# Optimization experiments

Hardware: AMD Instinct MI355X
Metric: run time of the kernel (lower is better)

Reference implementation:

```python
"""Two layers of a hybrid diffusion / flow-matching backbone over latent tokens with a context prefix.

Each layer:
  (1) adaLN-modulated RMSNorm -> single combined input projection whose columns are partitioned into
      an HGRN2 head group (q, forward forget logits, backward forget logits, input, output gate), a
      Conformer convolution group (GLU halves) and two per-channel merge gates;
      branch A = bidirectional HGRN2 gated linear recurrence with state expansion (chunkwise form),
      branch B = Conformer convolution module (GLU -> depthwise conv 31 -> LayerNorm -> swish -> pointwise);
      merge = sigmoid(gate_A) * A + sigmoid(gate_B) * B, then one output projection; gated residual add.
  (2) adaLN-modulated RMSNorm -> ConvFFN (gated MLP with a 3x3 depthwise conv on the latent grid
      between up-projection and GELU); gated residual add.
Final RMSNorm. Context tokens share all weights, are modulated by c_ctx, and read only context;
latent HGRN2 scans start from the final context state of the same direction.

Inputs: x (BATCH, SEQ, D_MODEL), c (BATCH, D_MODEL), ctx (BATCH, CTX_LEN, D_MODEL), c_ctx (D_MODEL,),
        per-layer parameters stacked on a leading DEPTH axis.
Output: latent stream (BATCH, SEQ, D_MODEL).
"""
import jax, jax.numpy as jnp
from jax import lax
import numpy as np

D_MODEL = 1024
BATCH = 2
SEQ = 8192
DEPTH = 2

GRID_W = 64
CTX_LEN = 256
HG_HEAD_DIM = 128
HG_DIM = D_MODEL
HG_HEADS = HG_DIM // HG_HEAD_DIM
CHUNK = 64
CV_DIM = D_MODEL
CONV_K = 31
FFN_DIM = ((8 * D_MODEL // 3 + 255) // 256) * 256
FFN_K = 3
N_MOD = 6
EPS = 1e-6
G_MIN = 1e-6
SPLIT_SIZES = (HG_DIM, HG_DIM, HG_DIM, HG_DIM, HG_DIM, CV_DIM, CV_DIM, D_MODEL, D_MODEL)
P_TOTAL = 5 * HG_DIM + 2 * CV_DIM + 2 * D_MODEL


def rmsnorm(x, w):
    xf = x.astype(jnp.float32)
    y = xf * lax.rsqrt(jnp.mean(xf * xf, axis=-1, keepdims=True) + EPS)
    return (y * w.astype(jnp.float32)).astype(x.dtype)


def layernorm(x, w, b):
    xf = x.astype(jnp.float32)
    mu = jnp.mean(xf, axis=-1, keepdims=True)
    xc = xf - mu
    y = xc * lax.rsqrt(jnp.mean(xc * xc, axis=-1, keepdims=True) + EPS)
    return (y * w.astype(jnp.float32) + b.astype(jnp.float32)).astype(x.dtype)


def split_proj(p):
    return jnp.split(p, np.cumsum(SPLIT_SIZES)[:-1], axis=-1)


def heads(t):
    return t.reshape(t.shape[0], t.shape[1], HG_HEADS, HG_HEAD_DIM)


def dwconv1d(x, w, b):
    k = w.shape[0]
    y = lax.conv_general_dilated(x, w[:, None, :], window_strides=(1,), padding=[(k // 2, k // 2)],
                                 dimension_numbers=('NWC', 'WIO', 'NWC'), feature_group_count=x.shape[-1])
    return y + b


def dwconv2d(x, w, b):
    k = w.shape[0]
    y = lax.conv_general_dilated(x, w[:, :, None, :], window_strides=(1, 1),
                                 padding=[(k // 2, k // 2), (k // 2, k // 2)],
                                 dimension_numbers=('NHWC', 'HWIO', 'NHWC'), feature_group_count=x.shape[-1])
    return y + b


def gla_chunked(q, k, v, logf, s0):
    """S_t = diag(f_t) S_{t-1} + k_t v_t^T ; o_t = S_t^T q_t, chunkwise over CHUNK positions.
    q, k, logf: (B, L, H, DK); v: (B, L, H, DV); s0: (B, H, DK, DV). Returns o (B, L, H, DV), final state."""
    bsz, length, nh, _ = q.shape
    dv = v.shape[-1]
    n_chunks = length // CHUNK

    def to_chunks(t):
        return t.astype(jnp.float32).reshape(bsz, n_chunks, CHUNK, nh, t.shape[-1]).transpose(1, 0, 3, 2, 4)

    tril = jnp.tril(jnp.ones((CHUNK, CHUNK), dtype=bool))[:, :, None]

    def step(state, inp):
        qc, kc, vc, fc = inp
        b = jnp.cumsum(fc, axis=2)
        o_inter = jnp.einsum('bhtd,bhde->bhte', qc * jnp.exp(b), state)
        rel = b[:, :, :, None, :] - b[:, :, None, :, :]
        decay = jnp.where(tril, jnp.exp(jnp.minimum(rel, 0.0)), 0.0)
        scores = jnp.einsum('bhtd,bhsd,bhtsd->bhts', qc, kc, decay)
        o = o_inter + jnp.einsum('bhts,bhse->bhte', scores, vc)
        b_end = b[:, :, -1]
        new_state = jnp.exp(b_end)[..., None] * state + jnp.einsum(
            'bhsd,bhse->bhde', kc * jnp.exp(jnp.minimum(b_end[:, :, None, :] - b, 0.0)), vc)
        return new_state, o

    s_fin, o = lax.scan(step, s0.astype(jnp.float32),
                        (to_chunks(q), to_chunks(k), to_chunks(v), to_chunks(logf)))
    o = o.transpose(1, 0, 3, 2, 4).reshape(bsz, length, nh, dv)
    return o, s_fin


def hgrn2_gates(f_logit, lb):
    f = f_logit.astype(jnp.float32)
    lb = lb.astype(jnp.float32)
    g = lb + (1.0 - lb) * jax.nn.sigmoid(f)
    log_g = jnp.log(jnp.clip(g, G_MIN, 1.0))
    k = (1.0 - lb) * jax.nn.sigmoid(-f)
    return k, log_g


def hgrn2_bidir(q, i, f_fwd, f_bwd, lb_fwd, lb_bwd, s_fwd, s_bwd):
    q, i = heads(q), heads(i)
    k_f, lg_f = hgrn2_gates(heads(f_fwd), lb_fwd.reshape(HG_HEADS, HG_HEAD_DIM))
    k_b, lg_b = hgrn2_gates(heads(f_bwd), lb_bwd.reshape(HG_HEADS, HG_HEAD_DIM))
    o_f, sf = gla_chunked(q, k_f, i, lg_f, s_fwd)
    flip = lambda t: jnp.flip(t, axis=1)
    o_b, sb = gla_chunked(flip(q), flip(k_b), flip(i), flip(lg_b), s_bwd)
    return o_f + flip(o_b), sf, sb


def mixer_merge(o_hg, g, cv_a, cv_b, gate_hg, gate_cv, gn_w, w_hg_out, dw_w, dw_b, ln_w, ln_b, w_cv_out, w_out):
    bsz, length = g.shape[:2]
    o = rmsnorm(o_hg.astype(g.dtype), gn_w) * jax.nn.silu(heads(g))
    y_hg = o.reshape(bsz, length, HG_DIM) @ w_hg_out
    u = cv_a * jax.nn.sigmoid(cv_b)
    u = jax.nn.silu(layernorm(dwconv1d(u, dw_w, dw_b), ln_w, ln_b))
    y_cv = u @ w_cv_out
    y = jax.nn.sigmoid(gate_hg) * y_hg + jax.nn.sigmoid(gate_cv) * y_cv
    return y @ w_out


def conv_ffn(h, w_up, dw_w, dw_b, w_down):
    u, v = jnp.split(h @ w_up, 2, axis=-1)
    u = dwconv2d(u, dw_w, dw_b)
    return (jax.nn.gelu(u, approximate=False) * v) @ w_down


def setup_inputs(seed: int = 0) -> dict:
    key = jax.random.key(seed)
    ks = jax.random.split(key, 23)
    nrm = lambda k, shape, s: s * jax.random.normal(k, shape, jnp.float32)
    return {
        'x': nrm(ks[0], (BATCH, SEQ, D_MODEL), 1.0),
        'c': nrm(ks[1], (BATCH, D_MODEL), 1.0),
        'ctx': nrm(ks[2], (BATCH, CTX_LEN, D_MODEL), 1.0),
        'c_ctx': nrm(ks[3], (D_MODEL,), 1.0),
        'w_mod': nrm(ks[4], (DEPTH, D_MODEL, N_MOD * D_MODEL), 0.5 * D_MODEL ** -0.5),
        'b_mod': nrm(ks[5], (DEPTH, N_MOD * D_MODEL), 0.01),
        'norm1_w': 1.0 + nrm(ks[6], (DEPTH, D_MODEL), 0.02),
        'w_in': nrm(ks[7], (DEPTH, D_MODEL, P_TOTAL), D_MODEL ** -0.5),
        'hg_lb_logits': nrm(ks[8], (2, DEPTH, HG_DIM), 0.5),
        'hg_gnorm_w': 1.0 + nrm(ks[9], (DEPTH, HG_HEAD_DIM), 0.02),
        'w_hg_out': nrm(ks[10], (DEPTH, HG_DIM, D_MODEL), HG_DIM ** -0.5),
        'cv_dw_w': nrm(ks[11], (DEPTH, CONV_K, CV_DIM), CONV_K ** -0.5),
        'cv_dw_b': nrm(ks[12], (DEPTH, CV_DIM), 0.01),
        'cv_ln_w': 1.0 + nrm(ks[13], (DEPTH, CV_DIM), 0.02),
        'cv_ln_b': nrm(ks[14], (DEPTH, CV_DIM), 0.01),
        'w_cv_out': nrm(ks[15], (DEPTH, CV_DIM, D_MODEL), CV_DIM ** -0.5),
        'w_out': nrm(ks[16], (DEPTH, D_MODEL, D_MODEL), D_MODEL ** -0.5),
        'norm2_w': 1.0 + nrm(ks[17], (DEPTH, D_MODEL), 0.02),
        'w_up': nrm(ks[18], (DEPTH, D_MODEL, 2 * FFN_DIM), D_MODEL ** -0.5),
        'ffn_dw_w': nrm(ks[19], (DEPTH, FFN_K, FFN_K, FFN_DIM), 1.0 / FFN_K),
        'ffn_dw_b': nrm(ks[20], (DEPTH, FFN_DIM), 0.01),
        'w_down': nrm(ks[21], (DEPTH, FFN_DIM, D_MODEL), FFN_DIM ** -0.5),
        'final_norm_w': 1.0 + nrm(ks[22], (D_MODEL,), 0.02),
    }


def reference(x, c, ctx, c_ctx, w_mod, b_mod, norm1_w, w_in, hg_lb_logits, hg_gnorm_w, w_hg_out,
              cv_dw_w, cv_dw_b, cv_ln_w, cv_ln_b, w_cv_out, w_out, norm2_w, w_up, ffn_dw_w, ffn_dw_b,
              w_down, final_norm_w):
    bsz, length, _ = x.shape
    rows = length // GRID_W
    lb_sm = jax.nn.softmax(hg_lb_logits.astype(jnp.float32), axis=1)
    lbs = jnp.cumsum(lb_sm, axis=1) - lb_sm[:, :1]
    cx = ctx
    zero_state = jnp.zeros((bsz, HG_HEADS, HG_HEAD_DIM, HG_HEAD_DIM), jnp.float32)
    for l in range(DEPTH):
        mod = (jax.nn.silu(c) @ w_mod[l] + b_mod[l])[:, None, :]
        mod_c = jax.nn.silu(c_ctx) @ w_mod[l] + b_mod[l]
        sh1, sc1, gt1, sh2, sc2, gt2 = jnp.split(mod, N_MOD, axis=-1)
        csh1, csc1, cgt1, csh2, csc2, cgt2 = jnp.split(mod_c, N_MOD, axis=-1)

        h = rmsnorm(x, norm1_w[l]) * (1 + sc1) + sh1
        hc = rmsnorm(cx, norm1_w[l]) * (1 + csc1) + csh1
        pq, pff, pfb, pi, pg, pa, pb, pgh, pgc = split_proj(h @ w_in[l])
        cq, cff, cfb, ci, cg, ca, cb, cgh, cgc = split_proj(hc @ w_in[l])
        o_ctx, s_f, s_b = hgrn2_bidir(cq, ci, cff, cfb, lbs[0, l], lbs[1, l], zero_state, zero_state)
        o_lat, _, _ = hgrn2_bidir(pq, pi, pff, pfb, lbs[0, l], lbs[1, l], s_f, s_b)
        layer_w = (hg_gnorm_w[l], w_hg_out[l], cv_dw_w[l], cv_dw_b[l], cv_ln_w[l], cv_ln_b[l], w_cv_out[l], w_out[l])
        x = x + gt1 * mixer_merge(o_lat, pg, pa, pb, pgh, pgc, *layer_w)

        h2 = (rmsnorm(x, norm2_w[l]) * (1 + sc2) + sh2).reshape(bsz, rows, GRID_W, D_MODEL)
        x = x + gt2 * conv_ffn(h2, w_up[l], ffn_dw_w[l], ffn_dw_b[l], w_down[l]).reshape(bsz, length, D_MODEL)

        if l < DEPTH - 1:
            cx = cx + cgt1 * mixer_merge(o_ctx, cg, ca, cb, cgh, cgc, *layer_w)
            hc2 = (rmsnorm(cx, norm2_w[l]) * (1 + csc2) + csh2)[:, None]
            cx = cx + cgt2 * conv_ffn(hc2, w_up[l], ffn_dw_w[l], ffn_dw_b[l], w_down[l])[:, 0]
    return rmsnorm(x, final_norm_w)
```

## Files before the change

kernel.hip:

```cpp
#include <hip/hip_runtime.h>
#include <cstdio>
#include <cstdint>

#ifndef MK_N_LAUNCHES
#define MK_N_LAUNCHES 1
#endif

#define LAS __attribute__((address_space(3)))
#define GAS __attribute__((address_space(1)))
typedef unsigned short bf16_t;
typedef short bf16x8 __attribute__((ext_vector_type(8)));
typedef float f32x4 __attribute__((ext_vector_type(4)));
typedef float f32x2 __attribute__((ext_vector_type(2)));
typedef float f32x16 __attribute__((ext_vector_type(16)));
typedef unsigned u32x4 __attribute__((ext_vector_type(4)));
typedef unsigned u32x2 __attribute__((ext_vector_type(2)));
typedef GAS unsigned gu32;

constexpr int D = 1024, BATCH = 2, SEQ = 8192, CTXL = 256, DEPTH = 2;
constexpr int ML = BATCH * SEQ, MC = BATCH * CTXL, MT = ML + MC;
constexpr int PIN = 9216, FFN = 2816, NUP = 2 * FFN, NH = 8, HD = 128, NMOD = 6 * D;
constexpr int GRIDW = 64, CONVK = 31;
constexpr float EPS = 1e-6f, GMIN = 1e-6f;
constexpr int NWAVES = 8, NTHR = 512;

constexpr size_t MiB = 1u << 20;
constexpr size_t RB = (size_t)MT * D * 2;
constexpr size_t WS_CTL = 0, CTL_ZERO_BYTES = 128 * 1024;
constexpr size_t WS_MODP = 1 * MiB;
constexpr size_t WS_MOD = WS_MODP + (size_t)2 * 16 * 3 * NMOD * 4;
constexpr size_t WS_BIASIN = WS_MOD + (size_t)2 * 3 * NMOD * 4;
constexpr size_t WS_BIASUP = WS_BIASIN + (size_t)2 * 3 * PIN * 4;
constexpr size_t WS_BIASP = WS_BIASUP + (size_t)2 * 3 * NUP * 4;
constexpr size_t WS_BIASP2 = WS_BIASP + (size_t)16 * 3 * PIN * 4;
constexpr size_t WS_SSQ = WS_BIASP2 + (size_t)16 * 3 * NUP * 4;
constexpr size_t WS_DV = WS_SSQ + (size_t)MT * 16 * 4;
constexpr size_t WS_CX = WS_DV + (size_t)1056 * 128 * 4;
constexpr size_t WS_SMALL_END = WS_CX + (size_t)MC * D * 4;
static_assert(WS_SMALL_END <= 11 * MiB, "small region");
constexpr size_t WS_W = 11 * MiB;
constexpr size_t WO_IN = 0, WO_HG = (size_t)PIN * D * 2, WO_CV = WO_HG + (size_t)D * D * 2, WO_OUT = WO_CV + (size_t)D * D * 2,
                 WO_UP = WO_OUT + (size_t)D * D * 2, WO_DOWN = WO_UP + (size_t)NUP * D * 2, WO_END = WO_DOWN + (size_t)D * FFN * 2;
static_assert(WO_END <= 41 * MiB, "weights");
constexpr size_t WS_XB = 52 * MiB;
constexpr size_t WS_BIG = 85 * MiB;
constexpr size_t WS_QV = WS_BIG;
constexpr size_t WS_S2 = WS_BIG + 2 * RB;
constexpr size_t WS_S3 = WS_BIG + 3 * RB;
constexpr size_t WS_ST = WS_BIG + 4 * RB;
constexpr size_t WS_UV = WS_BIG;
constexpr size_t WS_END = WS_BIG + 6 * RB;
static_assert(WS_END + 16 * 65536 <= 288 * MiB && (size_t)MT * NUP * 2 <= 6 * RB, "ws map");

constexpr int CW_BAR = 4096;
constexpr int CW_CNT_MOD = 8192;
constexpr int CW_CNT_IN = 8192 + 64;
constexpr int CW_CNT_UP = CW_CNT_IN + 2 * 288;
constexpr int CW_SPLIT = 20480;
constexpr int CW_FIN = 16384;

constexpr int RING_BYTES = 131072;
constexpr int LDSCTL_OFF = RING_BYTES + 8192;
constexpr int LDS_BYTES = 147456;

typedef __bf16 bf16x2_t __attribute__((ext_vector_type(2)));
__device__ __forceinline__ unsigned pk2(float lo, float hi) { const f32x2 v = {lo, hi}; const bf16x2_t b = __builtin_convertvector(v, bf16x2_t); return __builtin_bit_cast(unsigned, b); }
__device__ __forceinline__ unsigned f2bf(float f) { return pk2(f, f) & 0xffffu; }
__device__ __forceinline__ float bf2f(unsigned b) { return __builtin_bit_cast(float, (b & 0xffffu) << 16); }
__device__ __forceinline__ float bflo(unsigned w) { return __builtin_bit_cast(float, w << 16); }
__device__ __forceinline__ float bfhi(unsigned w) { return __builtin_bit_cast(float, w & 0xffff0000u); }
__device__ __forceinline__ unsigned pkh2(float lo, float hi) { _Float16 a = (_Float16)lo, b = (_Float16)hi; return (unsigned)__builtin_bit_cast(unsigned short, a) | ((unsigned)__builtin_bit_cast(unsigned short, b) << 16); }
__device__ __forceinline__ float sigmoidf_(float x) { return __builtin_amdgcn_rcpf(1.0f + __builtin_amdgcn_exp2f(x * -1.4426950408889634f)); }
__device__ __forceinline__ float siluf_(float x) { return x * sigmoidf_(x); }
__device__ __forceinline__ float rsqrtf_(float x) { return __builtin_amdgcn_rsqf(x); }
__device__ __forceinline__ float wave_sum(float v) {
#pragma unroll
    for (int o = 1; o < 64; o <<= 1) v += __shfl_xor(v, o);
    return v;
}
__device__ __forceinline__ f32x2 gelu_pk(f32x2 v) {
    const f32x2 av = __builtin_elementwise_abs(v), d = av * 0.2316418882f + 1.0f;
    f32x2 t; t.x = __builtin_amdgcn_rcpf(d.x); t.y = __builtin_amdgcn_rcpf(d.y);
    f32x2 q = t * 0.5307027145f + (-0.7265760135f); q = q * t + 0.7107068705f; q = q * t + (-0.142248368f); q = q * t + 0.127414796f; q = q * t;
    const f32x2 s = (v * v) * (-0.72134752044f);
    f32x2 e; e.x = __builtin_amdgcn_exp2f(s.x); e.y = __builtin_amdgcn_exp2f(s.y);
    const f32x2 m = v * (q * e), r = v - m;
    f32x2 o; o.x = v.x < 0.f ? m.x : r.x; o.y = v.y < 0.f ? m.y : r.y; return o;
}
#define LDS_WAIT() asm volatile("s_waitcnt lgkmcnt(0)" ::: "memory")
#define VM_WAIT() asm volatile("s_waitcnt vmcnt(0)" ::: "memory")
#define RLX_AGENT __ATOMIC_RELAXED, __HIP_MEMORY_SCOPE_AGENT

namespace pg8 {
constexpr int BM = 256, BK = 64, HALF = 128, HTB = HALF * BK * 2, STAGE_BYTES = 8 * HTB, NXCD = 8, WGM = 6;
__host__ __device__ __forceinline__ int lds_byte(int r, int c) { const int st = (r >> 4) * 2 + (c >> 5), rr = r & 15, cc = c & 31, ob = rr * 64 + cc * 2; return st * 1024 + (ob ^ (((ob >> 9) & 1) << 5)); }
__host__ __device__ __forceinline__ void stage_rc(int b, int& R, int& C) { const int st = b / 1024, sb = b % 1024, swz = sb ^ (((sb >> 9) & 1) << 5); R = (st >> 1) * 16 + swz / 64; C = (st & 1) * 32 + (swz % 64) / 2; }
__host__ __device__ __forceinline__ int perm32(int rho) { const int n = rho >> 4, i = rho & 15; return 8 * (i >> 2) + 4 * n + (i & 3); }
struct Unit { int pm, pn; };
struct Gemm { const bf16_t* A; const bf16_t* Bt; int M, N, K, lda; };
struct StaticOrder {
    int nM, nN, nwg, G, c;
    __device__ void init(int M, int N, int G_, int c_) { nM = M / BM; nN = N / BM; nwg = nM * nN; G = G_; c = c_; }
    __device__ bool next(int i, Unit& u) const {
        const long L = (long)i * G + c; if (L >= nwg) return false;
        int wgid = (int)L; { const int q = nwg / NXCD, r = nwg % NXCD, xcd = wgid % NXCD, off = wgid / NXCD; wgid = (xcd < r ? xcd * (q + 1) : r * (q + 1) + (xcd - r) * q) + off; }
        const int nig = WGM * nN, gid = wgid / nig, fm = gid * WGM, gsz = (nM - fm) < WGM ? (nM - fm) : WGM;
        u.pm = fm + ((wgid % nig) % gsz); u.pn = (wgid % nig) / gsz; return true;
    }
};
template <class Epi>
__device__ __forceinline__ void gemm_phase(LAS unsigned char* lds, const int tid, const Gemm g, const StaticOrder& S, const Epi& E) {
    const int wid = __builtin_amdgcn_readfirstlane(tid >> 6), lane = tid & 63, wr = wid >> 2, wc = wid & 3, fr = lane & 15, fq = lane >> 4;
    const int K = g.K, nt = K / BK, lda = g.lda;
    unsigned voffA[2], voffB[2];
#pragma unroll
    for (int i = 0; i < 2; ++i) { int R, C; stage_rc(tid * 16 + i * 8192, R, C); const int Rb = (R & ~31) + perm32(R & 31);
        voffA[i] = (unsigned)(R * lda + C) * 2u; voffB[i] = (unsigned)(Rb * K + C) * 2u; }
    const size_t kstep = (size_t)(BK * 2);
    const size_t hstepA = (size_t)HALF * lda * 2, hstepB = (size_t)HALF * K * 2;
    const size_t tstepA = 2 * hstepA, tstepB = 2 * hstepB;
    const unsigned ldsw = (unsigned)wid * 1024u;
    const int aoff = lds_byte(wr * 64 + fr, fq * 8), boff = lds_byte(wc * 32 + fr, fq * 8);
#define PG8_SA(b, h) (((b) * 2 + (h)) * HTB)
#define PG8_SB(b, h) ((4 + (b) * 2 + (h)) * HTB)
#define PG8_STAGE(bufoff, gbase, voff) do { _Pragma("unroll") for (int _i = 0; _i < 2; ++_i) \
        __builtin_amdgcn_global_load_lds((const unsigned*)((const char*)(gbase) + (voff)[_i]), (LAS unsigned*)(lds + (bufoff) + ldsw + _i * 8192), 16, 0, 0); } while (0)
#define PG8_LDA(dst, b, h) do { _Pragma("unroll") for (int m = 0; m < 4; ++m) _Pragma("unroll") for (int k = 0; k < 2; ++k) dst[m][k] = *(const LAS bf16x8*)(lds + PG8_SA(b, h) + aoff + m * 2048 + k * 1024); } while (0)
#define PG8_LDB(dst, b, h) do { _Pragma("unroll") for (int n = 0; n < 2; ++n) _Pragma("unroll") for (int k = 0; k < 2; ++k) dst[n][k] = *(const LAS bf16x8*)(lds + PG8_SB(b, h) + boff + n * 2048 + k * 1024); } while (0)
#define PG8_MMA(ai, bj, At, Bt) do { __builtin_amdgcn_s_setprio(1); _Pragma("unroll") for (int m = 0; m < 4; ++m) _Pragma("unroll") for (int n = 0; n < 2; ++n) _Pragma("unroll") for (int k = 0; k < 2; ++k) \
        acc[ai][bj][m][n] = __builtin_amdgcn_mfma_f32_16x16x32_bf16(Bt[n][k], At[m][k], acc[ai][bj][m][n], 0, 0, 0); __builtin_amdgcn_s_setprio(0); } while (0)
#define PG8_WAIT_V(n) asm volatile("s_waitcnt vmcnt(" #n ")" ::: "memory")
#define PG8_WAIT_L(n) asm volatile("s_waitcnt lgkmcnt(" #n ")" ::: "memory")
#define PG8_BAR __builtin_amdgcn_s_barrier()
#define PG8_SCHED __builtin_amdgcn_sched_barrier(0)
    Unit cur, nxt; int ui = 0;
    if (!S.next(0, cur)) return;
    f32x4 acc[2][2][4][2];
#pragma unroll
    for (int a = 0; a < 2; ++a)
#pragma unroll
        for (int b = 0; b < 2; ++b)
#pragma unroll
            for (int m = 0; m < 4; ++m)
#pragma unroll
                for (int n = 0; n < 2; ++n) acc[a][b][m][n] = (f32x4){0.f, 0.f, 0.f, 0.f};
    bf16x8 At[4][2], B0[2][2], B1[2][2];
    const char* cA = (const char*)g.A + (size_t)cur.pm * tstepA; const char* cB = (const char*)g.Bt + (size_t)cur.pn * tstepB;
    PG8_STAGE(PG8_SB(0, 0), cB, voffB); PG8_STAGE(PG8_SB(0, 1), cB + hstepB, voffB); PG8_STAGE(PG8_SA(0, 0), cA, voffA); PG8_STAGE(PG8_SA(0, 1), cA + hstepA, voffA);
    if (wr == 1) PG8_BAR;
    PG8_WAIT_V(2); PG8_BAR;
    PG8_STAGE(PG8_SB(1, 0), cB + kstep, voffB); PG8_STAGE(PG8_SA(1, 0), cA + kstep, voffA); PG8_STAGE(PG8_SB(1, 1), cB + hstepB + kstep, voffB);
    PG8_WAIT_V(6); PG8_BAR;
    for (;;) {
        const bool has_next = S.next(ui + 1, nxt);
        const char* nA = has_next ? (const char*)g.A + (size_t)nxt.pm * tstepA : cA; const char* nB = has_next ? (const char*)g.Bt + (size_t)nxt.pn * tstepB : cB;
        for (int t = 0; t < nt; t += 2) {
            const bool last = (t == nt - 2);
            const char* a1 = cA + (size_t)(t + 1) * kstep;
            const char* a2 = last ? nA : cA + (size_t)(t + 2) * kstep; const char* b2 = last ? nB : cB + (size_t)(t + 2) * kstep;
            const char* a3 = a2 + kstep; const char* b3 = b2 + kstep;
            PG8_LDB(B0, 0, 0); PG8_LDB(B1, 0, 1); PG8_SCHED; PG8_LDA(At, 0, 0); PG8_STAGE(PG8_SA(1, 1), a1 + hstepA, voffA);
            PG8_WAIT_V(8); PG8_WAIT_L(0); PG8_BAR; PG8_MMA(0, 0, At, B0); PG8_MMA(0, 1, At, B1); PG8_BAR; PG8_SCHED;
            PG8_LDA(At, 0, 1); PG8_STAGE(PG8_SB(0, 0), b2, voffB); PG8_STAGE(PG8_SB(0, 1), b2 + hstepB, voffB); PG8_STAGE(PG8_SA(0, 0), a2, voffA);
            PG8_WAIT_V(8); PG8_WAIT_L(0); PG8_BAR; PG8_MMA(1, 0, At, B0); PG8_MMA(1, 1, At, B1); PG8_BAR; PG8_SCHED;
            PG8_LDB(B0, 1, 0); PG8_LDB(B1, 1, 1); PG8_SCHED; PG8_LDA(At, 1, 0); PG8_STAGE(PG8_SA(0, 1), a2 + hstepA, voffA);
            PG8_WAIT_V(8); PG8_WAIT_L(0); PG8_BAR; PG8_MMA(0, 0, At, B0); PG8_MMA(0, 1, At, B1); PG8_BAR; PG8_SCHED;
            PG8_LDA(At, 1, 1); PG8_STAGE(PG8_SB(1, 0), b3, voffB); PG8_STAGE(PG8_SB(1, 1), b3 + hstepB, voffB); PG8_STAGE(PG8_SA(1, 0), a3, voffA);
            PG8_WAIT_V(8); PG8_WAIT_L(0); PG8_BAR; PG8_MMA(1, 0, At, B0); PG8_MMA(1, 1, At, B1); PG8_BAR; PG8_SCHED;
        }
        if (wr == 0) PG8_BAR;
        E(acc, cur, 0, wr, wc, fr, fq);
        if (!has_next) break;
#pragma unroll
        for (int a = 0; a < 2; ++a)
#pragma unroll
            for (int b = 0; b < 2; ++b)
#pragma unroll
                for (int m = 0; m < 4; ++m)
#pragma unroll
                    for (int n = 0; n < 2; ++n) acc[a][b][m][n] = (f32x4){0.f, 0.f, 0.f, 0.f};
        cur = nxt; cA = nA; cB = nB; ++ui;
        if (wr == 1) PG8_BAR;
    }
    PG8_WAIT_V(0);
    PG8_BAR;
#undef PG8_SA
#undef PG8_SB
#undef PG8_STAGE
#undef PG8_LDA
#undef PG8_LDB
#undef PG8_MMA
#undef PG8_WAIT_V
#undef PG8_WAIT_L
#undef PG8_BAR
#undef PG8_SCHED
}
template <class Epi>
__device__ __forceinline__ void gemm_sub(LAS unsigned char* lds, const int tid, const Gemm g, const Unit u, const int sub, const Epi& E) {
    const int wid = __builtin_amdgcn_readfirstlane(tid >> 6), lane = tid & 63, wr = wid >> 2, wc = wid & 3, fr = lane & 15, fq = lane >> 4;
    const int ro = (sub >> 2) * 128 + (sub & 3) * 16, K = g.K, nt = K / BK, lda = g.lda;
    constexpr int SBUF = 2 * HTB + 4096;
    unsigned voffB[2], voffA;
#pragma unroll
    for (int i = 0; i < 2; ++i) { int R, C; stage_rc(tid * 16 + i * 8192, R, C); const int Rb = (R & ~31) + perm32(R & 31); voffB[i] = (unsigned)(Rb * K + C) * 2u; }
    { int R, C; stage_rc((tid & 255) * 16, R, C); voffA = (unsigned)(((R & 15) + 64 * (R >> 4)) * lda + C) * 2u; }
    const char* cA = (const char*)g.A + (size_t)(u.pm * BM + ro) * lda * 2;
    const char* cB = (const char*)g.Bt + (size_t)u.pn * BM * K * 2;
    const size_t hstepB = (size_t)HALF * K * 2;
    const unsigned ldsw = (unsigned)wid * 1024u, ldswA = (unsigned)(wid & 3) * 1024u;
    const int aoff = lds_byte(wr * 16 + fr, fq * 8), boff = lds_byte(wc * 32 + fr, fq * 8);
#define PGS_STAGE(t_, b_) do { const char* gb_ = cB + (size_t)(t_) * (BK * 2); const char* ga_ = cA + (size_t)(t_) * (BK * 2); LAS unsigned char* lb_ = lds + (b_) * SBUF; \
        _Pragma("unroll") for (int h_ = 0; h_ < 2; ++h_) _Pragma("unroll") for (int i_ = 0; i_ < 2; ++i_) \
            __builtin_amdgcn_global_load_lds((const unsigned*)(gb_ + h_ * hstepB + voffB[i_]), (LAS unsigned*)(lb_ + h_ * HTB + ldsw + i_ * 8192), 16, 0, 0); \
        __builtin_amdgcn_global_load_lds((const unsigned*)(ga_ + voffA), (LAS unsigned*)(lb_ + 2 * HTB + ldswA), 16, 0, 0); } while (0)
    f32x4 acc[1][2][1][2];
#pragma unroll
    for (int bj = 0; bj < 2; ++bj)
#pragma unroll
        for (int n = 0; n < 2; ++n) acc[0][bj][0][n] = (f32x4){0.f, 0.f, 0.f, 0.f};
    __builtin_amdgcn_s_barrier();
    PGS_STAGE(0, 0); PGS_STAGE(1, 1);
    int bc = 0;
#pragma unroll 1
    for (int t = 0; t < nt; ++t) {
        if (t + 1 < nt) asm volatile("s_waitcnt vmcnt(5)" ::: "memory"); else asm volatile("s_waitcnt vmcnt(0)" ::: "memory");
        __builtin_amdgcn_s_barrier();
        if (t + 2 < nt) { const int bn = bc + 2 >= 3 ? bc - 1 : bc + 2; PGS_STAGE(t + 2, bn); }
        const LAS unsigned char* lb = lds + bc * SBUF;
        bf16x8 At[2], Bf[2][2][2];
#pragma unroll
        for (int k = 0; k < 2; ++k) At[k] = *(const LAS bf16x8*)(lb + 2 * HTB + aoff + k * 1024);
#pragma unroll
        for (int bj = 0; bj < 2; ++bj)
#pragma unroll
            for (int n = 0; n < 2; ++n)
#pragma unroll
                for (int k = 0; k < 2; ++k) Bf[bj][n][k] = *(const LAS bf16x8*)(lb + bj * HTB + boff + n * 2048 + k * 1024);
#pragma unroll
        for (int k = 0; k < 2; ++k)
#pragma unroll
            for (int bj = 0; bj < 2; ++bj)
#pragma unroll
                for (int n = 0; n < 2; ++n) acc[0][bj][0][n] = __builtin_amdgcn_mfma_f32_16x16x32_bf16(Bf[bj][n][k], At[k], acc[0][bj][0][n], 0, 0, 0);
        bc = bc + 1 == 3 ? 0 : bc + 1;
    }
#undef PGS_STAGE
    E(acc, u, ro, wr, wc, fr, fq);
}
}

#define XB_TMO      128
#define XB_XCNT(j)  (256  + 64 * (j))
#define XB_XSUB(j)  (1280 + 64 * (j))
#define XB_XGEN(j)  (2304 + 64 * (j))
#define XB_TOP      3328
#define XB_TOPGEN   3392
#define XCD_BAR_WORDS 3456
#define XB_SPIN_CAP (1u << 18)
__device__ __forceinline__ unsigned xb_ld(unsigned* p)              { return __hip_atomic_load(p, __ATOMIC_RELAXED, __HIP_MEMORY_SCOPE_AGENT); }
__device__ __forceinline__ unsigned xb_add(unsigned* p, unsigned v) { return __hip_atomic_fetch_add(p, v, __ATOMIC_RELAXED, __HIP_MEMORY_SCOPE_AGENT); }
__device__ __forceinline__ unsigned xb_xcc_id() { return (unsigned)__builtin_amdgcn_s_getreg((3 << 11) | 20) & 0xFu; }
#define XB_SPIN(cond, bar) do { unsigned _sp = 0; while (cond) { __builtin_amdgcn_s_sleep(1); \
    if ((++_sp & 255u) == 0u) { if (xb_ld(&(bar)[XB_TMO])) break; if (_sp > XB_SPIN_CAP) { atomicAdd(&(bar)[XB_TMO], 1u); break; } } } } while (0)
struct XcdBarrier { unsigned* bar; unsigned x; volatile LAS unsigned* st; };
__device__ __forceinline__ XcdBarrier xcd_barrier_post(unsigned* bar, volatile LAS unsigned* st, int tid) {
    XcdBarrier b; b.bar = bar; b.x = xb_xcc_id(); b.st = st;
    if (tid == 0) (void)xb_add(&bar[XB_XCNT(b.x)], 1u);
    return b;
}
__device__ __forceinline__ void xcd_barrier_complete(unsigned* bar, unsigned x, unsigned& nloc, unsigned& nx) {
    const unsigned G = gridDim.x * gridDim.y * gridDim.z;
    unsigned sum, cnt, mine, sp = 0u;
    for (;;) {
        sum = 0u; cnt = 0u; mine = 0u;
#pragma unroll
        for (unsigned j = 0; j < 16; ++j) { const unsigned c = xb_ld(&bar[XB_XCNT(j)]); sum += c; cnt += (c > 0u) ? 1u : 0u; mine = (j == x) ? c : mine; }
        if (sum == G) break;
        __builtin_amdgcn_s_sleep(1);
        if ((++sp & 255u) == 0u) { if (xb_ld(&bar[XB_TMO])) break; if (sp > XB_SPIN_CAP) { atomicAdd(&bar[XB_TMO], 1u); break; } }
    }
    nloc = mine > 0u ? mine : 1u; nx = cnt > 0u ? cnt : 1u;
}
__device__ __forceinline__ void xcd_barrier(const XcdBarrier& b, int tid) {
    asm volatile("s_waitcnt vmcnt(0)" ::: "memory");
    __syncthreads();
    if (tid == 0) {
        unsigned* bar = b.bar;
        __builtin_amdgcn_s_waitcnt(0);
        unsigned nloc = b.st[0], nx = b.st[1];
        if (nloc == 0u) { xcd_barrier_complete(bar, b.x, nloc, nx); b.st[0] = nloc; b.st[1] = nx; }
        const unsigned old = xb_add(&bar[XB_XSUB(b.x)], 1u);
        const unsigned gen = old / nloc;
        if (old + 1u == (gen + 1u) * nloc) {
            __builtin_amdgcn_fence(__ATOMIC_RELEASE, "agent");
            asm volatile("s_waitcnt vmcnt(0)" ::: "memory");
            const unsigned og = xb_add(&bar[XB_TOP], 1u);
            const unsigned tg = og / nx;
            if (og + 1u == (tg + 1u) * nx) xb_add(&bar[XB_TOPGEN], 1u);
            else XB_SPIN(xb_ld(&bar[XB_TOPGEN]) == tg, bar);
            __builtin_amdgcn_fence(__ATOMIC_ACQUIRE, "agent");
            xb_add(&bar[XB_XGEN(b.x)], 1u);
            asm volatile("s_waitcnt vmcnt(0)" ::: "memory");
        } else {
            XB_SPIN(xb_ld(&bar[XB_XGEN(b.x)]) == gen, bar);
            __builtin_amdgcn_fence(__ATOMIC_ACQUIRE, "agent");
            asm volatile("s_waitcnt vmcnt(0)" ::: "memory");
        }
    }
    __syncthreads();
}

#define XS_XCNT(j) (64 * (j))
#define XS_TOP 1024
__device__ __forceinline__ void split_arrive(const XcdBarrier& b, unsigned* w, int tid) {
    if (b.st == nullptr) return;
    asm volatile("s_waitcnt vmcnt(0)" ::: "memory");
    __syncthreads();
    if (tid == 0) {
        unsigned nloc = b.st[0], nx = b.st[1];
        if (nloc == 0u) { xcd_barrier_complete(b.bar, b.x, nloc, nx); b.st[0] = nloc; b.st[1] = nx; }
        const unsigned old = xb_add(&w[XS_XCNT(b.x)], 1u);
        if (old + 1u == nloc) {
            __builtin_amdgcn_fence(__ATOMIC_RELEASE, "agent");
            asm volatile("s_waitcnt vmcnt(0)" ::: "memory");
            xb_add(&w[XS_TOP], 1u);
        }
    }
}
__device__ __forceinline__ void split_wait(const XcdBarrier& b, unsigned* w, int tid) {
    if (b.st == nullptr) return;
    if (tid == 0) {
        const unsigned nx = b.st[1];
        XB_SPIN(xb_ld(&w[XS_TOP]) < nx, b.bar);
        __builtin_amdgcn_fence(__ATOMIC_ACQUIRE, "agent");
        asm volatile("s_waitcnt vmcnt(0)" ::: "memory");
    }
    __syncthreads();
}

struct Args { const float* in[23]; float* out; unsigned char* ws; int ph_lo, ph_hi; int probe_mask, pad; };
struct Frame {
    LAS unsigned char* lds;
    int tid, lane, wave, G, vcu;
    const Args* a; float* out; unsigned char* ws;
};
__device__ __forceinline__ int mod_index(int row) { return row < SEQ ? 0 : (row < ML ? 1 : 2); }
__device__ __forceinline__ float* xrow_ptr(const Frame& F, int row) { return row < ML ? F.out + (size_t)row * D : (float*)(F.ws + WS_CX) + (size_t)(row - ML) * D; }

template <bool BIAS>
__device__ __forceinline__ void transpose_item(const float* W, int K, int N, bf16_t* WT, int kb, int n0, int vrow0, LAS float* scr, int lane,
                                               const float* sh  , float* biasp, int ldb) {
    const int k0 = 64 * kb;
    float tv[32];
#pragma unroll
    for (int i = 0; i < 32; ++i) tv[i] = W[(size_t)(k0 + 2 * i + (lane >> 5)) * N + n0 + (lane & 31)];
#pragma unroll
    for (int i = 0; i < 32; ++i) scr[(2 * i + (lane >> 5)) * 33 + (lane & 31)] = tv[i];
    if (BIAS) { scr[64 * 33 + lane] = sh[k0 + lane]; scr[64 * 33 + 64 + lane] = sh[NMOD + k0 + lane]; scr[64 * 33 + 128 + lane] = sh[2 * NMOD + k0 + lane]; }
    LDS_WAIT(); asm volatile("" ::: "memory");
    const int c = lane & 7;
#pragma unroll
    for (int j = 0; j < 4; ++j) { const int n = (lane >> 3) + 8 * j; const LAS float* s = scr + (8 * c) * 33 + n;
        u32x4 o; o.x = pk2(s[0 * 33], s[1 * 33]); o.y = pk2(s[2 * 33], s[3 * 33]); o.z = pk2(s[4 * 33], s[5 * 33]); o.w = pk2(s[6 * 33], s[7 * 33]);
        *(GAS u32x4*)(WT + (size_t)(vrow0 + n) * K + k0 + 8 * c) = o; }
    if (BIAS) {
        const int n = lane & 31, hf = lane >> 5; float p0 = 0.f, p1 = 0.f, p2 = 0.f;
#pragma unroll 8
        for (int i = 0; i < 32; ++i) { const int kk = hf * 32 + i; const float w = scr[kk * 33 + n]; p0 += scr[64 * 33 + kk] * w; p1 += scr[64 * 33 + 64 + kk] * w; p2 += scr[64 * 33 + 128 + kk] * w; }
        p0 += __shfl_xor(p0, 32); p1 += __shfl_xor(p1, 32); p2 += __shfl_xor(p2, 32);
        if (lane < 32) { __hip_atomic_store(biasp + (size_t)(kb * 3 + 0) * ldb + vrow0 + n, p0, RLX_AGENT); __hip_atomic_store(biasp + (size_t)(kb * 3 + 1) * ldb + vrow0 + n, p1, RLX_AGENT); __hip_atomic_store(biasp + (size_t)(kb * 3 + 2) * ldb + vrow0 + n, p2, RLX_AGENT); }
    }
    LDS_WAIT(); asm volatile("" ::: "memory");
}
__device__ __forceinline__ void bias_finish(unsigned* cnt, const float* biasp, int ldb, int vrow0, float* bias  , int lane) {
    VM_WAIT();
    unsigned old = 0;
    if (lane == 0) old = __hip_atomic_fetch_add(cnt, 1u, RLX_AGENT);
    old = __builtin_amdgcn_readfirstlane(old);
    if ((old & 15u) == 15u) {
        if (lane < 32) {
#pragma unroll
            for (int j = 0; j < 3; ++j) { float s = 0.f;
#pragma unroll
                for (int kb = 0; kb < 16; ++kb) s += __hip_atomic_load(biasp + (size_t)(kb * 3 + j) * ldb + vrow0 + lane, RLX_AGENT);
                bias[(size_t)j * ldb + vrow0 + lane] = s; }
        }
    }
}
__device__ __forceinline__ int vcol_in(int n) {
    if (n < 5120 || n >= 7168) return n;
    const int isb = n >= 6144, c = n - (isb ? 6144 : 5120), t = c >> 7;
    return 5120 + t * 256 + isb * 128 + (c & 127);
}
enum { CV_HG = 1, CV_CV = 2, CV_OUT = 4, CV_DOWN = 8, CV_IN = 16  , CV_UP = 32, CV_IN2 = 64   };
__device__ __forceinline__ void convert_weights(const Frame& F, int l, int mask, int first_cu = 0) {
    LAS float* scr = (LAS float*)(F.lds + F.wave * 16384);
    if ((int)blockIdx.x < first_cu) return;
    const int gw = first_cu ? ((int)blockIdx.x - first_cu) * NWAVES + F.wave : F.vcu * NWAVES + F.wave, NGW = (F.G - first_cu) * NWAVES;
    bf16_t* Wb = (bf16_t*)(F.ws + WS_W);
    const float* modf = (const float*)(F.ws + WS_MOD) + (size_t)l * 3 * NMOD;
    constexpr int I_SQ = 16 * 32, I_DN = 44 * 32, I_IN1 = 16 * 128, I_IN2 = 16 * 160, I_UP = 16 * 176;
    const int n_hg = (mask & CV_HG) ? I_SQ : 0, n_cv = (mask & CV_CV) ? I_SQ : 0, n_out = (mask & CV_OUT) ? I_SQ : 0, n_dn = (mask & CV_DOWN) ? I_DN : 0,
              n_in1 = (mask & CV_IN) ? I_IN1 : 0, n_in = n_in1 + ((mask & CV_IN2) ? I_IN2 : 0), n_up = (mask & CV_UP) ? I_UP : 0;
    const int total = n_hg + n_cv + n_out + n_dn + n_in + n_up;
    for (int it = gw; it < total; it += NGW) {
        int r = it;
        if (r < n_in) {
            const int cb = (r + ((mask & CV_IN) ? 0 : I_IN1)) / 16, kb = r % 16, n0 = cb * 32, v0 = vcol_in(n0);
            transpose_item<true>(F.a->in[7] + (size_t)l * D * PIN, D, PIN, Wb + WO_IN / 2, kb, n0, v0, scr, F.lane, modf + 0 * D  , (float*)(F.ws + WS_BIASP), PIN);
            bias_finish((unsigned*)(F.ws + WS_CTL) + CW_CNT_IN + l * 288 + cb, (const float*)(F.ws + WS_BIASP), PIN, v0, (float*)(F.ws + WS_BIASIN) + (size_t)l * 3 * PIN, F.lane);
            continue; } r -= n_in;
        if (r < n_up) {
            const int cb = r / 16, kb = r % 16, n0 = cb * 32;
            transpose_item<true>(F.a->in[18] + (size_t)l * D * NUP, D, NUP, Wb + WO_UP / 2, kb, n0, n0, scr, F.lane, modf + 3 * D  , (float*)(F.ws + WS_BIASP2), NUP);
            bias_finish((unsigned*)(F.ws + WS_CTL) + CW_CNT_UP + l * 176 + cb, (const float*)(F.ws + WS_BIASP2), NUP, n0, (float*)(F.ws + WS_BIASUP) + (size_t)l * 3 * NUP, F.lane);
            continue; } r -= n_up;
        if (r < n_hg) { transpose_item<false>(F.a->in[10] + (size_t)l * D * D, D, D, Wb + WO_HG / 2, r / 32, (r % 32) * 32, (r % 32) * 32, scr, F.lane, nullptr, nullptr, 0); continue; } r -= n_hg;
        if (r < n_cv) { transpose_item<false>(F.a->in[15] + (size_t)l * D * D, D, D, Wb + WO_CV / 2, r / 32, (r % 32) * 32, (r % 32) * 32, scr, F.lane, nullptr, nullptr, 0); continue; } r -= n_cv;
        if (r < n_out) { transpose_item<false>(F.a->in[16] + (size_t)l * D * D, D, D, Wb + WO_OUT / 2, r / 32, (r % 32) * 32, (r % 32) * 32, scr, F.lane, nullptr, nullptr, 0); continue; } r -= n_out;
        transpose_item<false>(F.a->in[21] + (size_t)l * FFN * D, FFN, D, Wb + WO_DOWN / 2, r / 32, (r % 32) * 32, (r % 32) * 32, scr, F.lane, nullptr, nullptr, 0);
    }
}

__device__ __forceinline__ void mod_gemv(const Frame& F) {
    const int gw = F.vcu * NWAVES + F.wave, NGW = F.G * NWAVES, lane = F.lane;
    float* modp = (float*)(F.ws + WS_MODP); float* modf = (float*)(F.ws + WS_MOD);
    for (int it = gw; it < 2 * 24 * 16; it += NGW) {
        const int l = it / 384, r = it % 384, cg = r / 16, ks = r % 16, k0 = 64 * ks;
        const float c0 = F.a->in[1][k0 + lane], c1 = F.a->in[1][D + k0 + lane], c2 = F.a->in[3][k0 + lane];
        const float s0 = siluf_(c0), s1 = siluf_(c1), s2 = siluf_(c2);
        const float* Wp = F.a->in[4] + ((size_t)l * D + k0) * NMOD + cg * 256 + lane * 4;
        f32x4 a0 = {0.f, 0.f, 0.f, 0.f}, a1 = a0, a2 = a0;
#pragma unroll 16
        for (int kk = 0; kk < 64; ++kk) {
            const f32x4 w = *(const f32x4*)(Wp + (size_t)kk * NMOD);
            a0 += __shfl(s0, kk) * w; a1 += __shfl(s1, kk) * w; a2 += __shfl(s2, kk) * w;
        }
        const size_t po = ((size_t)(l * 16 + ks) * 3) * NMOD + cg * 256 + lane * 4;
#pragma unroll
        for (int q = 0; q < 4; ++q) { __hip_atomic_store(modp + po + q, a0[q], RLX_AGENT); __hip_atomic_store(modp + po + NMOD + q, a1[q], RLX_AGENT); __hip_atomic_store(modp + po + 2 * NMOD + q, a2[q], RLX_AGENT); }
        VM_WAIT();
        unsigned old = 0;
        if (lane == 0) old = __hip_atomic_fetch_add((unsigned*)(F.ws + WS_CTL) + CW_CNT_MOD + l * 24 + cg, 1u, RLX_AGENT);
        old = __builtin_amdgcn_readfirstlane(old);
        if ((old & 15u) == 15u) {
            const f32x4 bm = *(const f32x4*)(F.a->in[5] + (size_t)l * NMOD + cg * 256 + lane * 4);
#pragma unroll
            for (int j = 0; j < 3; ++j) { f32x4 s = bm;
                for (int k2 = 0; k2 < 16; ++k2) { const float* p = modp + ((size_t)(l * 16 + k2) * 3 + j) * NMOD + cg * 256 + lane * 4;
                    f32x4 v; v.x = __hip_atomic_load(p, RLX_AGENT); v.y = __hip_atomic_load(p + 1, RLX_AGENT); v.z = __hip_atomic_load(p + 2, RLX_AGENT); v.w = __hip_atomic_load(p + 3, RLX_AGENT); s += v; }
                *(f32x4*)(modf + ((size_t)l * 3 + j) * NMOD + cg * 256 + lane * 4) = s; }
        }
    }
}

__device__ __forceinline__ void xb_init(const Frame& F) {
    const int gw = F.vcu * NWAVES + F.wave, NGW = F.G * NWAVES, lane = F.lane;
    const float* modf = (const float*)(F.ws + WS_MOD);
    bf16_t* xb = (bf16_t*)(F.ws + WS_XB); float* ssq = (float*)(F.ws + WS_SSQ);
    f32x4 nx[4];
    auto load_row = [&](int row) {
        const float* src = row < ML ? F.a->in[0] + (size_t)row * D : F.a->in[2] + (size_t)(row - ML) * D;
#pragma unroll
        for (int q = 0; q < 4; ++q) nx[q] = *(const f32x4*)(src + 256 * q + 4 * lane);
    };
    if (gw < MT) load_row(gw);
    for (int row = gw; row < MT; row += NGW) {
        const int j = mod_index(row);
        f32x4 v[4];
#pragma unroll
        for (int q = 0; q < 4; ++q) v[q] = nx[q];
        if (row + NGW < MT) load_row(row + NGW);
        float s = 0.f;
#pragma unroll
        for (int q = 0; q < 4; ++q) {
            const int c = 256 * q + 4 * lane;
            s += (v[q].x * v[q].x + v[q].y * v[q].y) + (v[q].z * v[q].z + v[q].w * v[q].w);
            const f32x4 nw = *(const f32x4*)(F.a->in[6] + c), sc = *(const f32x4*)(modf + (size_t)j * NMOD + D + c);
            const f32x4 o = v[q] * nw * (sc + 1.0f);
            u32x2 w; w.x = pk2(o.x, o.y); w.y = pk2(o.z, o.w);
            *(u32x2*)(xb + (size_t)row * D + c) = w;
        }
        s = wave_sum(s);
        if (lane < 16) ssq[(size_t)row * 16 + lane] = lane == 0 ? s : 0.f;
    }
}

struct EpiCommon {
    __device__ static __forceinline__ float rstd_of(const float* ssq, int row) {
        const f32x4 a = *(const f32x4*)(ssq + (size_t)row * 16), b = *(const f32x4*)(ssq + (size_t)row * 16 + 4), c = *(const f32x4*)(ssq + (size_t)row * 16 + 8), d = *(const f32x4*)(ssq + (size_t)row * 16 + 12);
        const float s = ((a.x + a.y) + (a.z + a.w)) + ((b.x + b.y) + (b.z + b.w)) + ((c.x + c.y) + (c.z + c.w)) + ((d.x + d.y) + (d.z + d.w));
        return rsqrtf_(s * (1.0f / D) + EPS);
    }
    __device__ static __forceinline__ const LAS float* rstd_tile(const float* ssq, int row0, int wr, int wc, int fr, int fq) {
        LAS float* rsl = (LAS float*)((LAS unsigned char*)0 + pg8::STAGE_BYTES);
        const int tid = (wr * 4 + wc) * 64 + fq * 16 + fr;
        __builtin_amdgcn_s_barrier();
        if (tid < 256) rsl[tid] = rstd_of(ssq, row0 + tid);
        asm volatile("s_waitcnt lgkmcnt(0)" ::: "memory");
        __builtin_amdgcn_s_barrier();
        return rsl + wr * 64 + fr;
    }
};
struct EpiG1 {
    const float* ssq; const float* bias;
    bf16_t* QV; unsigned short* Ff; unsigned short* Fb;
    template <int NA, int NM> __device__ __forceinline__ void operator()(const f32x4 (&acc)[NA][2][NM][2], const pg8::Unit& u, int ro, int wr, int wc, int fr, int fq) const {
        const int j = u.pm < 32 ? 0 : (u.pm < 64 ? 1 : 2), type = u.pn >> 2;
        const int colt = u.pn * 256 + wc * 32 + 8 * fq;
        const LAS float* rsl = EpiCommon::rstd_tile(ssq, u.pm * 256, wr, wc, fr, fq);
        f32x4 bv[2][2];
#pragma unroll
        for (int bj = 0; bj < 2; ++bj)
#pragma unroll
            for (int n = 0; n < 2; ++n) bv[bj][n] = *(const f32x4*)(bias + (size_t)j * PIN + colt + bj * 128 + 4 * n);
#pragma unroll
        for (int ai = 0; ai < NA; ++ai)
#pragma unroll
            for (int m = 0; m < NM; ++m) {
                const int row = u.pm * 256 + ro + ai * 128 + wr * 64 + m * 16 + fr;
                const float rs = rsl[ro + ai * 128 + m * 16];
#pragma unroll
                for (int bj = 0; bj < 2; ++bj) {
                    const f32x4 v0 = acc[ai][bj][m][0] * rs + bv[bj][0], v1 = acc[ai][bj][m][1] * rs + bv[bj][1];
                    const int c = colt + bj * 128;
                    u32x4 w;
                    if (type == 1 || type == 2) {
                        f32x4 c0, c1;
                        c0.x = __builtin_amdgcn_rcpf(1.0f + __builtin_amdgcn_exp2f(v0.x * 1.4426950408889634f)); c0.y = __builtin_amdgcn_rcpf(1.0f + __builtin_amdgcn_exp2f(v0.y * 1.4426950408889634f));
                        c0.z = __builtin_amdgcn_rcpf(1.0f + __builtin_amdgcn_exp2f(v0.z * 1.4426950408889634f)); c0.w = __builtin_amdgcn_rcpf(1.0f + __builtin_amdgcn_exp2f(v0.w * 1.4426950408889634f));
                        c1.x = __builtin_amdgcn_rcpf(1.0f + __builtin_amdgcn_exp2f(v1.x * 1.4426950408889634f)); c1.y = __builtin_amdgcn_rcpf(1.0f + __builtin_amdgcn_exp2f(v1.y * 1.4426950408889634f));
                        c1.z = __builtin_amdgcn_rcpf(1.0f + __builtin_amdgcn_exp2f(v1.z * 1.4426950408889634f)); c1.w = __builtin_amdgcn_rcpf(1.0f + __builtin_amdgcn_exp2f(v1.w * 1.4426950408889634f));
                        w.x = pkh2(c0.x, c0.y); w.y = pkh2(c0.z, c0.w); w.z = pkh2(c1.x, c1.y); w.w = pkh2(c1.z, c1.w);
                        unsigned short* dst = (type == 1 ? Ff : Fb) + (size_t)row * D + (c - type * 1024);
                        *(u32x4*)dst = w;
                    } else {
                        w.x = pk2(v0.x, v0.y); w.y = pk2(v0.z, v0.w); w.z = pk2(v1.x, v1.y); w.w = pk2(v1.z, v1.w);
                        bf16_t* dst = QV + (size_t)row * 2048 + (type == 0 ? c : 1024 + (c - 3072));
                        *(u32x4*)dst = w;
                    }
                }
            }
    }
};
struct EpiG2 {
    const float* ssq; const float* bias;
    bf16_t* QV; bf16_t* U; bf16_t* SGH; bf16_t* SGC; bool dry;
    template <int NA, int NM> __device__ __forceinline__ void operator()(const f32x4 (&acc)[NA][2][NM][2], const pg8::Unit& u, int ro, int wr, int wc, int fr, int fq) const {
        const int j = u.pm < 32 ? 0 : (u.pm < 64 ? 1 : 2);
        const int colt = 4096 + u.pn * 256 + wc * 32 + 8 * fq;
        const LAS float* rsl = EpiCommon::rstd_tile(ssq, u.pm * 256, wr, wc, fr, fq);
        f32x4 bv[2][2];
#pragma unroll
        for (int bj = 0; bj < 2; ++bj)
#pragma unroll
            for (int n = 0; n < 2; ++n) bv[bj][n] = *(const f32x4*)(bias + (size_t)j * PIN + colt + bj * 128 + 4 * n);
#pragma unroll
        for (int ai = 0; ai < NA; ++ai)
#pragma unroll
            for (int m = 0; m < NM; ++m) {
                const int row = u.pm * 256 + ro + ai * 128 + wr * 64 + m * 16 + fr;
                const float rs = rsl[ro + ai * 128 + m * 16];
                f32x4 v[2][2];
#pragma unroll
                for (int bj = 0; bj < 2; ++bj) { v[bj][0] = acc[ai][bj][m][0] * rs + bv[bj][0]; v[bj][1] = acc[ai][bj][m][1] * rs + bv[bj][1]; }
                if (u.pn < 4) {
#pragma unroll
                    for (int bj = 0; bj < 2; ++bj) {
                        bf16_t* p = QV + (size_t)row * 2048 + (colt - 4096) + bj * 128;
                        const u32x4 on = *(const u32x4*)p;
                        u32x4 w;
                        w.x = pk2(bflo(on.x) * siluf_(v[bj][0].x), bfhi(on.x) * siluf_(v[bj][0].y)); w.y = pk2(bflo(on.y) * siluf_(v[bj][0].z), bfhi(on.y) * siluf_(v[bj][0].w));
                        w.z = pk2(bflo(on.z) * siluf_(v[bj][1].x), bfhi(on.z) * siluf_(v[bj][1].y)); w.w = pk2(bflo(on.w) * siluf_(v[bj][1].z), bfhi(on.w) * siluf_(v[bj][1].w));
                        if (!dry) *(u32x4*)p = w; else asm volatile("" :: "v"(w));
                    }
                } else if (u.pn < 12) {
                    const int t = u.pn - 4;
                    const f32x4 a0 = v[0][0], a1 = v[0][1], b0 = v[1][0], b1 = v[1][1];
                    u32x4 w;
                    w.x = pk2(a0.x * sigmoidf_(b0.x), a0.y * sigmoidf_(b0.y)); w.y = pk2(a0.z * sigmoidf_(b0.z), a0.w * sigmoidf_(b0.w));
                    w.z = pk2(a1.x * sigmoidf_(b1.x), a1.y * sigmoidf_(b1.y)); w.w = pk2(a1.z * sigmoidf_(b1.z), a1.w * sigmoidf_(b1.w));
                    *(u32x4*)(U + (size_t)row * D + t * 128 + wc * 32 + 8 * fq) = w;
                } else {
                    bf16_t* base = (u.pn < 16 ? SGH : SGC) + (size_t)row * D + ((u.pn & 3) * 256 + wc * 32 + 8 * fq);
#pragma unroll
                    for (int bj = 0; bj < 2; ++bj) {
                        u32x4 w;
                        w.x = pk2(sigmoidf_(v[bj][0].x), sigmoidf_(v[bj][0].y)); w.y = pk2(sigmoidf_(v[bj][0].z), sigmoidf_(v[bj][0].w));
                        w.z = pk2(sigmoidf_(v[bj][1].x), sigmoidf_(v[bj][1].y)); w.w = pk2(sigmoidf_(v[bj][1].z), sigmoidf_(v[bj][1].w));
                        *(u32x4*)(base + bj * 128) = w;
                    }
                }
            }
    }
};
template <int PASS> struct EpiY {
    const bf16_t* SG; bf16_t* Y; const bf16_t* T;
    template <int NA, int NM> __device__ __forceinline__ void operator()(const f32x4 (&acc)[NA][2][NM][2], const pg8::Unit& u, int ro, int wr, int wc, int fr, int fq) const {
        const int colt = u.pn * 256 + wc * 32 + 8 * fq;
#pragma unroll
        for (int ai = 0; ai < NA; ++ai) {
#pragma unroll
            for (int mp = 0; mp < NM; mp += 2) {
            u32x4 g[4][2], t[4][2];
#pragma unroll
            for (int m = mp; m < (NM < 2 ? NM : mp + 2); ++m)
#pragma unroll
                for (int bj = 0; bj < 2; ++bj) {
                    const size_t o = (size_t)(u.pm * 256 + ro + ai * 128 + wr * 64 + m * 16 + fr) * D + colt + bj * 128;
                    g[m][bj] = *(const u32x4*)(SG + o);
                    if (PASS == 2) t[m][bj] = *(const u32x4*)(T + o);
                }
#pragma unroll
            for (int m = mp; m < (NM < 2 ? NM : mp + 2); ++m)
#pragma unroll
                for (int bj = 0; bj < 2; ++bj) {
                    const size_t o = (size_t)(u.pm * 256 + ro + ai * 128 + wr * 64 + m * 16 + fr) * D + colt + bj * 128;
                    const u32x4 gg = g[m][bj];
                    f32x4 v0 = acc[ai][bj][m][0], v1 = acc[ai][bj][m][1];
                    v0.x *= bflo(gg.x); v0.y *= bfhi(gg.x); v0.z *= bflo(gg.y); v0.w *= bfhi(gg.y);
                    v1.x *= bflo(gg.z); v1.y *= bfhi(gg.z); v1.z *= bflo(gg.w); v1.w *= bfhi(gg.w);
                    if (PASS == 2) { const u32x4 tt = t[m][bj];
                        v0.x += bflo(tt.x); v0.y += bfhi(tt.x); v0.z += bflo(tt.y); v0.w += bfhi(tt.y);
                        v1.x += bflo(tt.z); v1.y += bfhi(tt.z); v1.z += bflo(tt.w); v1.w += bfhi(tt.w); }
                    u32x4 w; w.x = pk2(v0.x, v0.y); w.y = pk2(v0.z, v0.w); w.z = pk2(v1.x, v1.y); w.w = pk2(v1.z, v1.w);
                    *(u32x4*)(Y + o) = w;
                }
            }
        }
    }
};
struct EpiRes {
    const float* slat; const float* sctx;
    float* xlat; float* xctx; const float* gate  ; const float* nw  ; const float* nsc  ;
    bf16_t* xb; float* ssq; bool dry;
    template <int NA, int NM> __device__ __forceinline__ void operator()(const f32x4 (&acc)[NA][2][NM][2], const pg8::Unit& u, int ro, int wr, int wc, int fr, int fq) const {
        const int j = u.pm < 32 ? 0 : (u.pm < 64 ? 1 : 2);
        const int colt = u.pn * 256 + wc * 32 + 8 * fq;
        LAS f32x4* cs = (LAS f32x4*)((LAS unsigned char*)0 + pg8::STAGE_BYTES) + ((wr * 4 + wc) * 4 + fq) * 8;
#pragma unroll
        for (int bj = 0; bj < 2; ++bj)
#pragma unroll
            for (int n = 0; n < 2; ++n) {
                const f32x4 gvv = *(const f32x4*)(gate + (size_t)j * NMOD + colt + bj * 128 + 4 * n);
                f32x4 svv = (f32x4){0.f, 0.f, 0.f, 0.f};
                if (nw) svv = *(const f32x4*)(nw + colt + bj * 128 + 4 * n) * (*(const f32x4*)(nsc + (size_t)j * NMOD + colt + bj * 128 + 4 * n) + 1.0f);
                if (fr == 0) { cs[bj * 2 + n] = gvv; cs[4 + bj * 2 + n] = svv; }
            }
#pragma unroll
        for (int ai = 0; ai < NA; ++ai)
#pragma unroll
            for (int mp = 0; mp < NM; mp += 2) {
                constexpr int MB = NM < 2 ? NM : 2;
                f32x4 xv[MB][2][2];
#pragma unroll
                for (int mi = 0; mi < MB; ++mi) {
                    const int row = u.pm * 256 + ro + ai * 128 + wr * 64 + (mp + mi) * 16 + fr;
                    const float* xs = (row < ML ? slat + (size_t)row * D : sctx + (size_t)(row - ML) * D) + colt;
#pragma unroll
                    for (int bj = 0; bj < 2; ++bj) { xv[mi][bj][0] = *(const f32x4*)(xs + bj * 128); xv[mi][bj][1] = *(const f32x4*)(xs + bj * 128 + 4); }
                }
                asm volatile("" ::: "memory");
#pragma unroll
                for (int mi = 0; mi < MB; ++mi) {
                    const int m = mp + mi;
                    const int row = u.pm * 256 + ro + ai * 128 + wr * 64 + m * 16 + fr;
                    float* xr = (row < ML ? xlat + (size_t)row * D : xctx + (size_t)(row - ML) * D) + colt;
                    float s = 0.f;
#pragma unroll
                    for (int bj = 0; bj < 2; ++bj) {
                        f32x4 x0 = xv[mi][bj][0], x1 = xv[mi][bj][1];
                        x0 += cs[bj * 2] * acc[ai][bj][m][0]; x1 += cs[bj * 2 + 1] * acc[ai][bj][m][1];
                        if (!dry) { *(f32x4*)(xr + bj * 128) = x0; *(f32x4*)(xr + bj * 128 + 4) = x1; }
                        s += ((x0.x * x0.x + x0.y * x0.y) + (x0.z * x0.z + x0.w * x0.w)) + ((x1.x * x1.x + x1.y * x1.y) + (x1.z * x1.z + x1.w * x1.w));
                        if (nw) { const f32x4 o0 = x0 * cs[4 + bj * 2], o1 = x1 * cs[4 + bj * 2 + 1];
                            u32x4 w; w.x = pk2(o0.x, o0.y); w.y = pk2(o0.z, o0.w); w.z = pk2(o1.x, o1.y); w.w = pk2(o1.z, o1.w);
                            if (!dry) *(u32x4*)(xb + (size_t)row * D + colt + bj * 128) = w; else asm volatile("" :: "v"(w)); }
                    }
                    s += __shfl_xor(s, 16); s += __shfl_xor(s, 32);
                    if (fq == 0 && !dry) ssq[(size_t)row * 16 + u.pn * 4 + wc] = s;
                }
            }
    }
};
struct EpiFinal {
    float* xio; const float* gate  ; const float* fnw; float* ssq; unsigned* cnt  ;
    __device__ __forceinline__ void operator()(f32x4 (&acc)[2][2][4][2], const pg8::Unit& u, int  , int wr, int wc, int fr, int fq) const {
        const int j = u.pm < 32 ? 0 : 1;
        const int colt = u.pn * 256 + wc * 32 + 8 * fq;
        f32x4 gv[2][2];
#pragma unroll
        for (int bj = 0; bj < 2; ++bj)
#pragma unroll
            for (int n = 0; n < 2; ++n) gv[bj][n] = *(const f32x4*)(gate + (size_t)j * NMOD + colt + bj * 128 + 4 * n);
#pragma unroll
        for (int ai = 0; ai < 2; ++ai)
#pragma unroll
            for (int m = 0; m < 4; ++m) {
                const int row = u.pm * 256 + ai * 128 + wr * 64 + m * 16 + fr;
                const float* xr = xio + (size_t)row * D + colt;
                float sq = 0.f;
#pragma unroll
                for (int bj = 0; bj < 2; ++bj) {
                    const f32x4 x0 = *(const f32x4*)(xr + bj * 128) + gv[bj][0] * acc[ai][bj][m][0], x1 = *(const f32x4*)(xr + bj * 128 + 4) + gv[bj][1] * acc[ai][bj][m][1];
                    acc[ai][bj][m][0] = x0; acc[ai][bj][m][1] = x1;
                    sq += ((x0.x * x0.x + x0.y * x0.y) + (x0.z * x0.z + x0.w * x0.w)) + ((x1.x * x1.x + x1.y * x1.y) + (x1.z * x1.z + x1.w * x1.w));
                }
                sq += __shfl_xor(sq, 16); sq += __shfl_xor(sq, 32);
                if (fq == 0) __hip_atomic_store(ssq + (size_t)row * 16 + u.pn * 4 + wc, sq, RLX_AGENT);
            }
        VM_WAIT();
        unsigned* c = cnt + 64 * u.pm;
        if ((threadIdx.x & 63) == 0) __hip_atomic_fetch_add(c, 1u, RLX_AGENT);
        {   unsigned spins = 0;
            while ((unsigned)__builtin_amdgcn_readfirstlane(__hip_atomic_load(c, RLX_AGENT)) < 32u && ++spins < (1u << 22)) __builtin_amdgcn_s_sleep(2);
        }
        __builtin_amdgcn_fence(__ATOMIC_ACQUIRE, "agent");
        VM_WAIT();
        f32x4 wv[2][2];
#pragma unroll
        for (int bj = 0; bj < 2; ++bj)
#pragma unroll
            for (int n = 0; n < 2; ++n) wv[bj][n] = *(const f32x4*)(fnw + colt + bj * 128 + 4 * n);
#pragma unroll
        for (int ai = 0; ai < 2; ++ai)
#pragma unroll
            for (int m = 0; m < 4; ++m) {
                const int row = u.pm * 256 + ai * 128 + wr * 64 + m * 16 + fr;
                const float rs = EpiCommon::rstd_of(ssq, row);
                float* xr = xio + (size_t)row * D + colt;
#pragma unroll
                for (int bj = 0; bj < 2; ++bj) { *(f32x4*)(xr + bj * 128) = acc[ai][bj][m][0] * rs * wv[bj][0]; *(f32x4*)(xr + bj * 128 + 4) = acc[ai][bj][m][1] * rs * wv[bj][1]; }
            }
    }
};
struct EpiUp {
    const float* ssq; const float* bias;
    bf16_t* UV;
    template <int NA, int NM> __device__ __forceinline__ void operator()(const f32x4 (&acc)[NA][2][NM][2], const pg8::Unit& u, int ro, int wr, int wc, int fr, int fq) const {
        const int j = u.pm < 32 ? 0 : (u.pm < 64 ? 1 : 2);
        const int colt = u.pn * 256 + wc * 32 + 8 * fq;
        const LAS float* rsl = EpiCommon::rstd_tile(ssq, u.pm * 256, wr, wc, fr, fq);
        f32x4 bv[2][2];
#pragma unroll
        for (int bj = 0; bj < 2; ++bj)
#pragma unroll
            for (int n = 0; n < 2; ++n) bv[bj][n] = *(const f32x4*)(bias + (size_t)j * NUP + colt + bj * 128 + 4 * n);
#pragma unroll
        for (int ai = 0; ai < NA; ++ai)
#pragma unroll
            for (int m = 0; m < NM; ++m) {
                const int row = u.pm * 256 + ro + ai * 128 + wr * 64 + m * 16 + fr;
                const float rs = rsl[ro + ai * 128 + m * 16];
#pragma unroll
                for (int bj = 0; bj < 2; ++bj) {
                    const f32x4 v0 = acc[ai][bj][m][0] * rs + bv[bj][0], v1 = acc[ai][bj][m][1] * rs + bv[bj][1];
                    u32x4 w; w.x = pk2(v0.x, v0.y); w.y = pk2(v0.z, v0.w); w.z = pk2(v1.x, v1.y); w.w = pk2(v1.z, v1.w);
                    *(u32x4*)(UV + (size_t)row * NUP + colt + bj * 128) = w;
                }
            }
    }
};

namespace hg {
constexpr int S128 = 272, S64 = 144;
constexpr int O_QH = 0, O_KH = O_QH + 64 * S128, O_KE = O_KH + 64 * S128, O_VT = O_KE + 128 * S64, O_ST = O_VT + 128 * S64, O_P = O_ST + 128 * S128,
              O_SEG = O_P + 64 * S64, O_CE = O_SEG + 8 * 128 * 4, O_EM = O_CE + 128 * 4, O_RMS = O_EM + 128 * 4, O_END = O_RMS + 64 * 4 * 4;
static_assert(O_END <= 131072, "hgrn lds");
constexpr float LOG2E = 1.4426950408889634f;
__device__ __forceinline__ float lb_of(const Frame& F, int l, int dir, int ch) {
    if (l == 0) return 0.f;
    const float x0 = F.a->in[8][(size_t)(dir * DEPTH + 0) * D + ch], x1 = F.a->in[8][(size_t)(dir * DEPTH + 1) * D + ch];
    return sigmoidf_(x1 - x0);
}
typedef _Float16 h2_t __attribute__((ext_vector_type(2)));
__device__ __forceinline__ __amdgpu_buffer_rsrc_t mk_rsrc(const void* p) { return __builtin_amdgcn_make_buffer_rsrc((void*)p, 0, 0x7ffffff0, 0x00020000); }
__device__ __forceinline__ void load8(unsigned (&dst)[8], __amdgpu_buffer_rsrc_t rs, unsigned lane_off_bytes, unsigned row0_off_bytes, unsigned stride_bytes) {
#pragma unroll
    for (int i = 0; i < 8; ++i) dst[i] = (unsigned)__builtin_amdgcn_raw_buffer_load_b32(rs, lane_off_bytes, row0_off_bytes + (unsigned)i * stride_bytes, 0);
}
__device__ __forceinline__ f32x2 ex2(f32x2 v) { return (f32x2){__builtin_amdgcn_exp2f(v.x), __builtin_amdgcn_exp2f(v.y)}; }
__device__ __forceinline__ f32x2 gates8(const unsigned (&rf)[8], f32x2 lb, f32x2 (&gg)[8], unsigned (&kk)[8]) {
    const f32x2 oml = 1.0f - lb;
#pragma unroll
    for (int i = 0; i < 8; ++i) {
        const f32x2 c = __builtin_convertvector(__builtin_bit_cast(h2_t, rf[i]), f32x2);
        const f32x2 kv = oml * c;
        f32x2 g = 1.0f - kv; g.x = fmaxf(g.x, GMIN); g.y = fmaxf(g.y, GMIN);
        gg[i] = g;
        kk[i] = pk2(kv.x, kv.y);
    }
    const f32x2 p0 = (gg[0] * gg[1]) * (gg[2] * gg[3]), p1 = (gg[4] * gg[5]) * (gg[6] * gg[7]);
    return (f32x2){__builtin_amdgcn_logf(p0.x) + __builtin_amdgcn_logf(p1.x), __builtin_amdgcn_logf(p0.y) + __builtin_amdgcn_logf(p1.y)};
}
template <int DIR>
__device__ __forceinline__ void decay8(const Frame& F, f32x2 tot, f32x2 (&gg)[8], f32x2 (&ke)[8], f32x2& cmid, f32x2& cend) {
    LAS f32x2* seg = (LAS f32x2*)(F.lds + O_SEG);
    const int w = F.wave;
    seg[w * 64 + F.lane] = tot;
    __syncthreads();
    f32x2 sv[8];
#pragma unroll
    for (int k = 0; k < 8; ++k) sv[k] = seg[k * 64 + F.lane];
    const f32x2 lo4 = (sv[0] + sv[1]) + (sv[2] + sv[3]), hi4 = (sv[4] + sv[5]) + (sv[6] + sv[7]);
    cend = lo4 + hi4; cmid = DIR == 0 ? lo4 : hi4;
    f32x2 before = {0.f, 0.f}, after = {0.f, 0.f};
#pragma unroll
    for (int k = 0; k < 8; ++k) { before += (k < w) ? sv[k] : (f32x2){0.f, 0.f}; after += (k > w) ? sv[k] : (f32x2){0.f, 0.f}; }
    const f32x2 off = DIR == 0 ? before : after, outer = DIR == 0 ? after : before;
    const f32x2 a0 = off - cmid;
    f32x2 e = ex2((f32x2){fminf(a0.x, 100.f), fminf(a0.y, 100.f)}), k = ex2(outer);
    if (DIR == 0) {
        ke[7] = k;
#pragma unroll
        for (int i = 6; i >= 0; --i) { k *= gg[i + 1]; ke[i] = k; }
#pragma unroll
        for (int i = 0; i < 8; ++i) { e *= gg[i]; gg[i] = e; }
    } else {
        ke[0] = k;
#pragma unroll
        for (int i = 1; i < 8; ++i) { k *= gg[i - 1]; ke[i] = k; }
#pragma unroll
        for (int i = 7; i >= 0; --i) { e *= gg[i]; gg[i] = e; }
    }
}
__device__ __forceinline__ void write_ke_vt8(const Frame& F, const f32x2 (&kef)[8], const unsigned (&kk)[8], const unsigned (&rv)[8], f32x2 cend) {
    LAS unsigned char* L = F.lds;
    const int w = F.wave;
    f32x2 ke[8];
#pragma unroll
    for (int i = 0; i < 8; ++i) ke[i] = (f32x2){bflo(kk[i]), bfhi(kk[i])} * kef[i];
    LAS unsigned char* kp = L + (2 * F.lane) * S64 + w * 16;
    *(LAS u32x4*)(kp + O_KE) = (u32x4){pk2(ke[0].x, ke[1].x), pk2(ke[2].x, ke[3].x), pk2(ke[4].x, ke[5].x), pk2(ke[6].x, ke[7].x)};
    *(LAS u32x4*)(kp + O_KE + S64) = (u32x4){pk2(ke[0].y, ke[1].y), pk2(ke[2].y, ke[3].y), pk2(ke[4].y, ke[5].y), pk2(ke[6].y, ke[7].y)};
    *(LAS u32x4*)(kp + O_VT) = (u32x4){__builtin_amdgcn_perm(rv[1], rv[0], 0x05040100u), __builtin_amdgcn_perm(rv[3], rv[2], 0x05040100u), __builtin_amdgcn_perm(rv[5], rv[4], 0x05040100u), __builtin_amdgcn_perm(rv[7], rv[6], 0x05040100u)};
    *(LAS u32x4*)(kp + O_VT + S64) = (u32x4){__builtin_amdgcn_perm(rv[1], rv[0], 0x07060302u), __builtin_amdgcn_perm(rv[3], rv[2], 0x07060302u), __builtin_amdgcn_perm(rv[5], rv[4], 0x07060302u), __builtin_amdgcn_perm(rv[7], rv[6], 0x07060302u)};
    if (w == 0) ((LAS f32x2*)(L + O_CE))[F.lane] = ex2(cend);
}
__device__ __forceinline__ void write_qh_kh8(const Frame& F, const f32x2 (&e1v)[8], const unsigned (&kk)[8], const unsigned (&rq)[8], f32x2 cmid) {
    LAS unsigned char* L = F.lds;
    const int w = F.wave;
    LAS unsigned char* tp = L + (8 * w) * S128 + F.lane * 4;
#pragma unroll
    for (int i = 0; i < 8; ++i) {
        const f32x2 e1 = e1v[i];
        const f32x2 e2 = {__builtin_amdgcn_rcpf(fmaxf(e1.x, 7.888609e-31f)), __builtin_amdgcn_rcpf(fmaxf(e1.y, 7.888609e-31f))};
        const f32x2 qh = (f32x2){bflo(rq[i]), bfhi(rq[i])} * e1, kh = (f32x2){bflo(kk[i]), bfhi(kk[i])} * e2;
        *(LAS unsigned*)(tp + O_QH + i * S128) = pk2(qh.x, qh.y);
        *(LAS unsigned*)(tp + O_KH + i * S128) = pk2(kh.x, kh.y);
    }
    if (w == 1) ((LAS f32x2*)(L + O_EM))[F.lane] = ex2(cmid);
}
__device__ __forceinline__ void state_update(const Frame& F, f32x16 (&S)[2]) {
    LAS unsigned char* L = F.lds;
    const int w = F.wave, lane = F.lane, r = lane & 31, hh = lane >> 5, db = w >> 1;
    const LAS float* ce = (const LAS float*)(L + O_CE) + 32 * db + 4 * hh;
    float dec[16];
#pragma unroll
    for (int g = 0; g < 4; ++g) { const f32x4 t = *(const LAS f32x4*)(ce + 8 * g); dec[4 * g] = t.x; dec[4 * g + 1] = t.y; dec[4 * g + 2] = t.z; dec[4 * g + 3] = t.w; }
    const LAS unsigned char* ap = L + O_KE + (32 * db + r) * S64 + 16 * hh;
#pragma unroll
    for (int blk = 0; blk < 2; ++blk) {
        const int eb = 2 * (w & 1) + blk;
        const LAS unsigned char* bp = L + O_VT + (32 * eb + r) * S64 + 16 * hh;
#pragma unroll
        for (int i = 0; i < 16; ++i) S[blk][i] *= dec[i];
#pragma unroll
        for (int kq = 0; kq < 4; ++kq) {
            const bf16x8 a = *(const LAS bf16x8*)(ap + 32 * kq);
            const bf16x8 b = *(const LAS bf16x8*)(bp + 32 * kq);
            S[blk] = __builtin_amdgcn_mfma_f32_32x32x16_bf16(a, b, S[blk], 0, 0, 0);
        }
    }
}
__device__ __forceinline__ void write_st(const Frame& F, const f32x16 (&S)[2]) {
    LAS unsigned char* L = F.lds;
    const int w = F.wave, lane = F.lane, r = lane & 31, hh = lane >> 5, db = w >> 1;
    const LAS float* em = (const LAS float*)(L + O_EM) + 32 * db + 4 * hh;
    f32x4 sc[4];
#pragma unroll
    for (int g = 0; g < 4; ++g) sc[g] = *(const LAS f32x4*)(em + 8 * g);
#pragma unroll
    for (int blk = 0; blk < 2; ++blk) {
        const int eb = 2 * (w & 1) + blk;
        LAS unsigned char* sp = L + O_ST + (32 * eb + r) * S128 + (32 * db + 4 * hh) * 2;
#pragma unroll
        for (int g = 0; g < 4; ++g) {
            u32x2 o; o.x = pk2(S[blk][4 * g] * sc[g].x, S[blk][4 * g + 1] * sc[g].y); o.y = pk2(S[blk][4 * g + 2] * sc[g].z, S[blk][4 * g + 3] * sc[g].w);
            *(LAS u32x2*)(sp + 16 * g) = o;
        }
    }
}
}

__device__ __forceinline__ void state_store(const Frame& F, float* base  , const f32x16 (&S)[2]) {
    const int w = F.wave, lane = F.lane, r = lane & 31, hh = lane >> 5, db = w >> 1;
    unsigned* ub = (unsigned*)base + (size_t)(16 * db + 2 * hh) * 128 + r;
#pragma unroll
    for (int blk = 0; blk < 2; ++blk) { unsigned* bp = ub + 32 * (2 * (w & 1) + blk);
#pragma unroll
        for (int g = 0; g < 4; ++g) { bp[(4 * g) * 128] = pk2(S[blk][4 * g], S[blk][4 * g + 1]); bp[(4 * g + 1) * 128] = pk2(S[blk][4 * g + 2], S[blk][4 * g + 3]); } }
}
__device__ __forceinline__ void state_load(const Frame& F, const float* base, f32x16 (&S)[2]) {
    const int w = F.wave, lane = F.lane, r = lane & 31, hh = lane >> 5, db = w >> 1;
    const unsigned* ub = (const unsigned*)base + (size_t)(16 * db + 2 * hh) * 128 + r;
#pragma unroll
    for (int blk = 0; blk < 2; ++blk) { const unsigned* bp = ub + 32 * (2 * (w & 1) + blk);
#pragma unroll
        for (int g = 0; g < 4; ++g) { const unsigned w0 = bp[(4 * g) * 128], w1 = bp[(4 * g + 1) * 128];
            S[blk][4 * g] = bflo(w0); S[blk][4 * g + 1] = bfhi(w0); S[blk][4 * g + 2] = bflo(w1); S[blk][4 * g + 3] = bfhi(w1); } }
}

__device__ __forceinline__ void hgrn_a_decode(int it, int& h, int& dir, int& row0) {
    if (it < 1024) { const int j = it & 31; dir = (it >> 5) & 1; h = (it >> 6) & 7; const int b = it >> 9; row0 = b * SEQ + 256 * j; }
    else { const int q = it - 1024; dir = q & 1; h = (q >> 1) & 7; const int b = q >> 4; row0 = ML + b * CTXL; }
}
__device__ __forceinline__ void hgrn_c_decode(int it, int& h, int& row0) {
    if (it < 512) { h = (it >> 5) & 7; row0 = (it >> 8) * SEQ + 256 * (it & 31); } else { const int q = it - 512; h = q & 7; row0 = ML + (q >> 3) * CTXL; }
}
template <int DIR>
__device__ __forceinline__ void hgrn_a_item(const Frame& F, int l, int it, int h, int row0, unsigned (&rf)[8], unsigned (&rv)[8], bool pre, int itn  ) {
    const bf16_t* QV = (const bf16_t*)(F.ws + WS_QV);
    float* ST = (float*)(F.ws + WS_ST); float* DV = (float*)(F.ws + WS_DV);
    const unsigned short* Fg = (const unsigned short*)(F.ws + (DIR == 0 ? WS_S2 : WS_S3));
    const int w = F.wave;
    const f32x2 lb = {hg::lb_of(F, l, DIR, h * 128 + 2 * F.lane), hg::lb_of(F, l, DIR, h * 128 + 2 * F.lane + 1)};
    f32x16 S[2];
#pragma unroll
    for (int i = 0; i < 16; ++i) { S[0][i] = 0.f; S[1][i] = 0.f; }
    f32x2 ctot = {0.f, 0.f};
    const __amdgpu_buffer_rsrc_t rsF = hg::mk_rsrc(Fg), rsQ = hg::mk_rsrc(QV);
    const unsigned lof = (unsigned)(h * 256 + F.lane * 4);
    if (!pre) { const int rowc = row0 + 64 * (DIR == 0 ? 0 : 3) + 8 * w;
      hg::load8(rf, rsF, lof, (unsigned)rowc * 2048u, 2048u); hg::load8(rv, rsQ, lof + 2048u, (unsigned)rowc * 4096u, 4096u); }
#pragma unroll 1
    for (int cc = 0; cc < 4; ++cc) {
        int rown = row0 + 64 * (DIR == 0 ? (cc < 3 ? cc + 1 : 3) : (cc < 3 ? 2 - cc : 0)) + 8 * w;
        const unsigned short* Fx = Fg; int hx = h;
        if (cc == 3 && itn >= 0) { int nd, nr; hgrn_a_decode(itn, hx, nd, nr); rown = nr + (nd ? 192 : 0) + 8 * w; Fx = (const unsigned short*)(F.ws + (nd ? WS_S3 : WS_S2)); }
        asm volatile("" : "+s"(rown));
        const __amdgpu_buffer_rsrc_t rsFx = hg::mk_rsrc(Fx);
        const unsigned lofx = (unsigned)(hx * 256 + F.lane * 4);
        f32x2 lg[8]; unsigned kk[8];
        const f32x2 tot = hg::gates8(rf, lb, lg, kk);
        hg::load8(rf, rsFx, lofx, (unsigned)rown * 2048u, 2048u);
        f32x2 cmid, cend;
        f32x2 kef[8];
        hg::decay8<DIR>(F, tot, lg, kef, cmid, cend);
        hg::write_ke_vt8(F, kef, kk, rv, cend);
        hg::load8(rv, rsQ, lofx + 2048u, (unsigned)rown * 4096u, 4096u);
        ctot += cend;
        __syncthreads();
        hg::state_update(F, S);
    }
    state_store(F, ST + (size_t)it * 16384, S);
    if (w == 0) ((f32x2*)(DV + (size_t)it * 128))[F.lane] = hg::ex2(ctot);
}
__device__ __forceinline__ void hgrn_phase_a(const Frame& F, int l, int ncu) {
    if ((int)blockIdx.x >= ncu) return;
    unsigned rf[8] = {}, rv[8] = {}; bool pre = false;
    for (int it = blockIdx.x; it < 1056; it += ncu) {
        int h, dir, row0; hgrn_a_decode(it, h, dir, row0);
        const int itn = it + ncu < 1056 ? it + ncu : -1;
        if (dir == 0) hgrn_a_item<0>(F, l, it, h, row0, rf, rv, pre, itn); else hgrn_a_item<1>(F, l, it, h, row0, rf, rv, pre, itn);
        pre = itn >= 0;
        __syncthreads();
    }
}
__device__ __forceinline__ void hgrn_scan(const Frame& F, bool dry) {
    unsigned* ST = (unsigned*)(F.ws + WS_ST); const float* DV = (const float*)(F.ws + WS_DV);
    const int nthreads = F.G * NTHR;
    for (int id = blockIdx.x * NTHR + F.tid; id < 32 * 64 * 32; id += nthreads) {
        const int e4 = id & 31, dp = (id >> 5) & 63, s = id >> 11;
        const int dir = s & 1;
        const u32x4 c0 = *(const u32x4*)(ST + (size_t)(1024 + s) * 16384 + dp * 128 + 4 * e4);
        f32x4 Sa = {bflo(c0.x), bflo(c0.y), bflo(c0.z), bflo(c0.w)}, Sb = {bfhi(c0.x), bfhi(c0.y), bfhi(c0.z), bfhi(c0.w)};
#pragma unroll 4
        for (int jj = 0; jj < 32; ++jj) {
            const int j = dir == 0 ? jj : 31 - jj, it = s * 32 + j;
            u32x4* p = (u32x4*)(ST + (size_t)it * 16384 + dp * 128 + 4 * e4);
            const u32x4 u = *p; const f32x2 dv = *(const f32x2*)(DV + (size_t)it * 128 + 2 * dp);
            if (!dry) *p = (u32x4){pk2(Sa.x, Sb.x), pk2(Sa.y, Sb.y), pk2(Sa.z, Sb.z), pk2(Sa.w, Sb.w)};
            Sa = Sa * dv.x + (f32x4){bflo(u.x), bflo(u.y), bflo(u.z), bflo(u.w)};
            Sb = Sb * dv.y + (f32x4){bfhi(u.x), bfhi(u.y), bfhi(u.z), bfhi(u.w)};
        }
    }
}
template <int DIR>
__device__ __forceinline__ void hgrn_c_dir(const Frame& F, int l, int it_lat  , int h, int row0, bf16_t* QV, unsigned* ofs  , bool dry,
                                           unsigned (&rf)[8], unsigned (&rq)[8], unsigned (&rv)[8], bool pre, int itn  ) {
    LAS unsigned char* L = F.lds;
    const int w = F.wave, lane = F.lane, tb = w >> 2, ebo = w & 3;
    const unsigned short* Fg = (const unsigned short*)(F.ws + (DIR == 0 ? WS_S2 : WS_S3));
    const f32x2 lb = {hg::lb_of(F, l, DIR, h * 128 + 2 * lane), hg::lb_of(F, l, DIR, h * 128 + 2 * lane + 1)};
    const float* ST = (const float*)(F.ws + WS_ST);
    f32x16 S[2];
    if (it_lat >= 0) state_load(F, ST + (size_t)(((it_lat >> 5) * 2 + DIR) * 32 + (it_lat & 31)) * 16384, S);
    else {
#pragma unroll
        for (int i = 0; i < 16; ++i) { S[0][i] = 0.f; S[1][i] = 0.f; }
    }
    const __amdgpu_buffer_rsrc_t rsF = hg::mk_rsrc(Fg), rsQ = hg::mk_rsrc(QV);
    const unsigned lof = (unsigned)(h * 256 + lane * 4);
    if (!pre) { const int rowc = row0 + 64 * (DIR == 0 ? 0 : 3) + 8 * w;
      hg::load8(rf, rsF, lof, (unsigned)rowc * 2048u, 2048u);
      hg::load8(rv, rsQ, lof + 2048u, (unsigned)rowc * 4096u, 4096u); hg::load8(rq, rsQ, lof, (unsigned)rowc * 4096u, 4096u); }
#pragma unroll 1
    for (int cc = 0; cc < 4; ++cc) {
        const int ch = DIR == 0 ? cc : 3 - cc, chn = DIR == 0 ? (cc < 3 ? cc + 1 : 3) : (cc < 3 ? 2 - cc : 0);
        int rowc = row0 + 64 * ch, rown = row0 + 64 * chn + 8 * w, r = lane & 31, hh = lane >> 5;
        const unsigned short* Fx = Fg; int hx = h;
        if (cc == 3) {
            if (DIR == 0) { rown = row0 + 192 + 8 * w; Fx = (const unsigned short*)(F.ws + WS_S3); }
            else if (itn >= 0) { int nr; hgrn_c_decode(itn, hx, nr); rown = nr + 8 * w; Fx = (const unsigned short*)(F.ws + WS_S2); }
        }
        asm volatile("" : "+s"(rowc), "+s"(rown));
        asm volatile("" : "+v"(r), "+v"(hh));
        const __amdgpu_buffer_rsrc_t rsFx = hg::mk_rsrc(Fx);
        const unsigned lofx = (unsigned)(hx * 256 + lane * 4);
        f32x2 lg[8]; unsigned kk[8];
        const f32x2 tot = hg::gates8(rf, lb, lg, kk);
        hg::load8(rf, rsFx, lofx, (unsigned)rown * 2048u, 2048u);
        f32x2 cmid, cend;
        f32x2 kef[8];
        hg::decay8<DIR>(F, tot, lg, kef, cmid, cend);
        hg::write_ke_vt8(F, kef, kk, rv, cend);
        hg::load8(rv, rsQ, lofx + 2048u, (unsigned)rown * 4096u, 4096u);
        hg::write_qh_kh8(F, lg, kk, rq, cmid);
        hg::load8(rq, rsQ, lofx, (unsigned)rown * 4096u, 4096u);
        __syncthreads();
        hg::write_st(F, S);
        if (w < 4) {
            const int sb = w >> 1, tbk = w & 1;
            const bool dead = DIR == 0 ? (sb == 1 && tbk == 0) : (sb == 0 && tbk == 1);
            f32x16 P;
#pragma unroll
            for (int i = 0; i < 16; ++i) P[i] = 0.f;
            if (!dead) {
                const LAS unsigned char* ap = L + hg::O_KH + (32 * sb + r) * hg::S128 + 16 * hh;
                const LAS unsigned char* bp = L + hg::O_QH + (32 * tbk + r) * hg::S128 + 16 * hh;
#pragma unroll
                for (int kq = 0; kq < 8; ++kq) {
                    const bf16x8 a = *(const LAS bf16x8*)(ap + 32 * kq);
                    const bf16x8 bb = *(const LAS bf16x8*)(bp + 32 * kq);
                    P = __builtin_amdgcn_mfma_f32_32x32x16_bf16(a, bb, P, 0, 0, 0);
                }
            }
            const int rel = 32 * (tbk - sb) + r - 4 * hh;
            LAS unsigned char* pp = L + hg::O_P + (32 * tbk + r) * hg::S64 + (32 * sb + 4 * hh) * 2;
#pragma unroll
            for (int g = 0; g < 4; ++g) {
                float v0 = P[4 * g], v1 = P[4 * g + 1], v2 = P[4 * g + 2], v3 = P[4 * g + 3];
                const int sl = 8 * g;
                if (DIR == 0) { v0 = (sl + 0 <= rel) ? v0 : 0.f; v1 = (sl + 1 <= rel) ? v1 : 0.f; v2 = (sl + 2 <= rel) ? v2 : 0.f; v3 = (sl + 3 <= rel) ? v3 : 0.f; }
                else          { v0 = (sl + 0 >= rel) ? v0 : 0.f; v1 = (sl + 1 >= rel) ? v1 : 0.f; v2 = (sl + 2 >= rel) ? v2 : 0.f; v3 = (sl + 3 >= rel) ? v3 : 0.f; }
                u32x2 o; o.x = pk2(v0, v1); o.y = pk2(v2, v3);
                *(LAS u32x2*)(pp + 16 * g) = o;
            }
        }
        __syncthreads();
        f32x16 o;
#pragma unroll
        for (int i = 0; i < 16; ++i) o[i] = 0.f;
        {   const LAS unsigned char* ap = L + hg::O_ST + (32 * ebo + r) * hg::S128 + 16 * hh;
            const LAS unsigned char* bp = L + hg::O_QH + (32 * tb + r) * hg::S128 + 16 * hh;
#pragma unroll 4
            for (int kq = 0; kq < 8; ++kq) {
                const bf16x8 a = *(const LAS bf16x8*)(ap + 32 * kq);
                const bf16x8 bb = *(const LAS bf16x8*)(bp + 32 * kq);
                o = __builtin_amdgcn_mfma_f32_32x32x16_bf16(a, bb, o, 0, 0, 0);
            }
        }
        {   const LAS unsigned char* ap = L + hg::O_VT + (32 * ebo + r) * hg::S64 + 16 * hh;
            const LAS unsigned char* bp = L + hg::O_P + (32 * tb + r) * hg::S64 + 16 * hh;
#pragma unroll
            for (int kq = 0; kq < 4; ++kq) {
                const bf16x8 a = *(const LAS bf16x8*)(ap + 32 * kq);
                const bf16x8 bb = *(const LAS bf16x8*)(bp + 32 * kq);
                o = __builtin_amdgcn_mfma_f32_32x32x16_bf16(a, bb, o, 0, 0, 0);
            }
        }
        hg::state_update(F, S);
        unsigned* ofp = ofs + ch * 4096 + F.tid;
        if (DIR == 0) {
#pragma unroll
            for (int i = 0; i < 8; ++i) { const unsigned ov = pk2(o[2 * i], o[2 * i + 1]); if (!dry) ofp[i * 512] = ov; else asm volatile("" :: "v"(ov)); }
        } else {
            float ss = 0.f;
#pragma unroll
            for (int i = 0; i < 8; ++i) { const unsigned ov = ofp[i * 512]; o[2 * i] += bflo(ov); o[2 * i + 1] += bfhi(ov); ss += o[2 * i] * o[2 * i] + o[2 * i + 1] * o[2 * i + 1]; }
            ss += __shfl_xor(ss, 32);
            LAS float* rms = (LAS float*)(L + hg::O_RMS) + (32 * tb + r) * 4;
            if (hh == 0) rms[ebo] = ss;
            __syncthreads();
            const f32x4 q4 = *(const LAS f32x4*)rms;
            const float rs = rsqrtf_(((q4.x + q4.y) + (q4.z + q4.w)) * (1.0f / HD) + EPS);
            const float* gwp = F.a->in[9] + (size_t)l * HD + 32 * ebo + 4 * hh;
            bf16_t* op = QV + (size_t)(rowc + 32 * tb) * 2048 + h * 128 + 32 * ebo;
            const unsigned loff = (unsigned)(r * 2048 + 4 * hh);
#pragma unroll
            for (int g = 0; g < 4; ++g) {
                const f32x4 gw = *(const f32x4*)(gwp + 8 * g);
                u32x2 ov; ov.x = pk2(o[4 * g] * rs * gw.x, o[4 * g + 1] * rs * gw.y); ov.y = pk2(o[4 * g + 2] * rs * gw.z, o[4 * g + 3] * rs * gw.w);
                if (!dry) *(u32x2*)(op + loff + 8 * g) = ov; else asm volatile("" :: "v"(ov));
            }
        }
    }
    __syncthreads();
}
__device__ __forceinline__ void hgrn_c_item(const Frame& F, int l, int it, int itn  , bool dry, unsigned (&rf)[8], unsigned (&rq)[8], unsigned (&rv)[8], bool& pre) {
    bf16_t* QV = (bf16_t*)(F.ws + WS_QV);
    int b, h, row0, itl;
    if (it < 512) { itl = it; const int j = it & 31; h = (it >> 5) & 7; b = it >> 8; row0 = b * SEQ + 256 * j; }
    else { itl = -1; const int q = it - 512; h = q & 7; b = q >> 3; row0 = ML + b * CTXL; }

    unsigned* ofs = itl >= 0 ? (unsigned*)(F.ws + WS_ST) + (size_t)(((itl >> 5) * 2 + 0) * 32 + (itl & 31)) * 16384 : (unsigned*)(F.ws + WS_END) + (size_t)(it - 512) * 16384;
    hgrn_c_dir<0>(F, l, itl, h, row0, QV, ofs, dry, rf, rq, rv, pre, -1);
    hgrn_c_dir<1>(F, l, itl, h, row0, QV, ofs, dry, rf, rq, rv, true, itn);
    pre = itn >= 0;
}

__device__ __forceinline__ void conv1d_phase(const Frame& F, int l, int nrows) {
    constexpr int TT = 16, NR = 48;
    const bf16_t* U = (const bf16_t*)(F.ws + WS_S2); bf16_t* QV = (bf16_t*)(F.ws + WS_QV);
    LAS unsigned char* ut = F.lds;
    LAS float* red = (LAS float*)F.lds;
    LAS float* red2 = (LAS float*)(F.lds + NR * 2048);
    LAS float* fin = red2 + 2 * TT * 32;
    const int tid = F.tid, c = 2 * tid;
    const float* wp = F.a->in[11] + (size_t)l * CONVK * D + c;
    const f32x2 cb = *(const f32x2*)(F.a->in[12] + (size_t)l * D + c), lw = *(const f32x2*)(F.a->in[13] + (size_t)l * D + c), lbv = *(const f32x2*)(F.a->in[14] + (size_t)l * D + c);
    const int srow = tid >> 7, scol = (tid & 127) * 8;
    u32x4 pre[NR / 4];
    auto load_tile = [&](int item) {
        const int r0 = item * TT;
        const int slo = r0 < ML ? (r0 / SEQ) * SEQ : ML + ((r0 - ML) / CTXL) * CTXL, shi = slo + (r0 < ML ? SEQ : CTXL);
#pragma unroll
        for (int k = 0; k < NR / 4; ++k) {
            const int rr = r0 - 15 + srow + 4 * k, rc = min(max(rr, slo), shi - 1); const unsigned msk = (unsigned)-(int)(rr == rc);
            const u32x4 v = *(const u32x4*)(U + (size_t)rc * D + scol);
            pre[k] = (u32x4){v.x & msk, v.y & msk, v.z & msk, v.w & msk};
        }
    };
    const int nI = nrows / TT, nfull = nI / F.G, ntail = nI - nfull * F.G, tbase = (F.G >= 128 && ntail <= F.G - 64) ? 64 : 0;
    auto item_of = [&](int k) -> int { if (k < nfull) return F.vcu + k * F.G; const int j = (int)blockIdx.x - tbase; return (k == nfull && j >= 0 && j < ntail) ? nfull * F.G + j : -1; };
    if (item_of(0) >= 0) load_tile(item_of(0));
    for (int k = 0; ; ++k) {
        const int it = item_of(k); if (it < 0) break;
        const int row0 = it * TT;
        __syncthreads();
#pragma unroll
        for (int k = 0; k < NR / 4; ++k) *(LAS u32x4*)(ut + (srow + 4 * k) * 2048 + scol * 2) = pre[k];
        __syncthreads();
        f32x2 y[TT];
#pragma unroll
        for (int t = 0; t < TT; ++t) y[t] = cb;
        const LAS unsigned char* up = ut + tid * 4;
        f32x2 wn[8];
#pragma unroll
        for (int j = 0; j < 8; ++j) wn[j] = *(const f32x2*)(wp + (size_t)j * D);
#pragma unroll 1
        for (int jb = 0; jb < 32; jb += 8) {
            f32x2 w[8];
#pragma unroll
            for (int j = 0; j < 8; ++j) w[j] = wn[j];
            const int jn = jb + 8 < 32 ? jb + 8 : 0;
#pragma unroll
            for (int j = 0; j < 8; ++j) wn[j] = (jn + j < CONVK) ? *(const f32x2*)(wp + (size_t)(jn + j) * D) : (f32x2){0.f, 0.f};
            const LAS unsigned char* ub = up + jb * 2048;
            f32x2 uu[TT + 7];
#pragma unroll
            for (int k = 0; k < TT + 7; ++k) { const unsigned v = *(const LAS unsigned*)(ub + k * 2048); uu[k] = (f32x2){bflo(v), bfhi(v)}; }
#pragma unroll
            for (int j = 0; j < 8; ++j) {
#pragma unroll
                for (int t = 0; t < TT; ++t) y[t] = __builtin_elementwise_fma(w[j], uu[j + t], y[t]);
            }
        }
        { const int nx_ = item_of(k + 1); load_tile(nx_ >= 0 ? nx_ : it); }
        __syncthreads();
#pragma unroll
        for (int t = 0; t < TT; ++t) { red[(2 * t) * 512 + tid] = y[t].x + y[t].y; red[(2 * t + 1) * 512 + tid] = y[t].x * y[t].x + y[t].y * y[t].y; }
        __syncthreads();
        {
#pragma unroll
            for (int rep = 0; rep < 2; ++rep) { const int o = tid + 512 * rep, st = o >> 5, part = o & 31; float sacc = 0.f;
#pragma unroll
                for (int k = 0; k < 16; ++k) sacc += red[st * 512 + part + 32 * k];
                red2[st * 32 + part] = sacc; }
        }
        __syncthreads();
        if (tid < TT) { float s1 = 0.f, s2 = 0.f;
#pragma unroll
            for (int k = 0; k < 32; ++k) { s1 += red2[(2 * tid) * 32 + ((k + tid) & 31)]; s2 += red2[(2 * tid + 1) * 32 + ((k + tid) & 31)]; }
            const float mean = s1 * (1.0f / D), var = fmaxf(s2 * (1.0f / D) - mean * mean, 0.f);
            fin[2 * tid] = mean; fin[2 * tid + 1] = rsqrtf_(var + EPS); }
        __syncthreads();
#pragma unroll
        for (int t = 0; t < TT; ++t) {
            const f32x2 mr = *(const LAS f32x2*)(fin + 2 * t);
            const float a0 = (y[t].x - mr.x) * mr.y * lw.x + lbv.x, a1 = (y[t].y - mr.x) * mr.y * lw.y + lbv.y;
            *(unsigned*)(QV + (size_t)(row0 + t) * 2048 + 1024 + c) = pk2(siluf_(a0), siluf_(a1));
        }
    }
}

__device__ __forceinline__ void conv2d_phase(const Frame& F, int l, bool with_ctx, bool dry) {
    bf16_t* UV = (bf16_t*)(F.ws + WS_UV);
    const float* W9 = F.a->in[19] + (size_t)l * 9 * FFN; const float* Bc = F.a->in[20] + (size_t)l * FFN;
    const int gw = F.vcu * NWAVES + F.wave, NGW = F.G * NWAVES, lane = F.lane;
    constexpr int NLAT = BATCH * (SEQ / 8) * 11, NCTX = BATCH * (CTXL / 8) * 11;
    const int total = NLAT + (with_ctx ? NCTX : 0);
    for (int it = gw; it < total; it += NGW) {
        const bool isctx = it >= NLAT;
        const int q = isctx ? it - NLAT : it, cc = q % 11, seg = q / 11;
        int tok0, c0, wlim; bool up_ok, dn_ok;
        if (!isctx) { const int b = seg >> 10, r = (seg >> 3) & 127; c0 = (seg & 7) * 8; tok0 = b * SEQ + r * GRIDW + c0; wlim = GRIDW; up_ok = r > 0; dn_ok = r < SEQ / GRIDW - 1; }
        else { const int b = seg >> 5; c0 = (seg & 31) * 8; tok0 = ML + b * CTXL + c0; wlim = CTXL; up_ok = false; dn_ok = false; }
        const int ch = cc * 256 + lane * 4;
        const float* wq = W9 + ch;
        f32x4 w[9];
#pragma unroll
        for (int k = 0; k < 9; ++k) w[k] = *(const f32x4*)(wq + (size_t)k * FFN);
        const f32x4 bias4 = *(const f32x4*)(Bc + ch);
        const bf16_t* ubase = UV + (size_t)tok0 * NUP + ch;
        u32x2 u[3][10];
#pragma unroll
        for (int dy = 0; dy < 3; ++dy) {
            const bool rok = dy == 1 ? true : (dy == 0 ? up_ok : dn_ok);
#pragma unroll
            for (int j = 0; j < 10; ++j) {
                const int col = c0 - 1 + j; const bool ok = rok && col >= 0 && col < wlim;
                const unsigned msk = (unsigned)-(int)ok;
                const long off = (long)(((dy - 1) * GRIDW + (j - 1)) & (int)msk) * NUP;
                const u32x2 t = *(const u32x2*)(ubase + off);
                u[dy][j] = (u32x2){t.x & msk, t.y & msk};
            }
        }
        u32x2 vv[8];
#pragma unroll
        for (int t = 0; t < 8; ++t) vv[t] = *(const u32x2*)(ubase + (size_t)t * NUP + FFN);
#pragma unroll
        for (int t = 0; t < 8; ++t) {
            f32x4 a = bias4;
#pragma unroll
            for (int dy = 0; dy < 3; ++dy)
#pragma unroll
                for (int dx = 0; dx < 3; ++dx) {
                    const u32x2 x = u[dy][t + dx]; const f32x4 ww = w[dy * 3 + dx];
                    a.x += ww.x * bflo(x.x); a.y += ww.y * bfhi(x.x); a.z += ww.z * bflo(x.y); a.w += ww.w * bfhi(x.y);
                }
            const f32x2 g0 = gelu_pk((f32x2){a.x, a.y}), g1 = gelu_pk((f32x2){a.z, a.w});
            u32x2 o; o.x = pk2(g0.x * bflo(vv[t].x), g0.y * bfhi(vv[t].x)); o.y = pk2(g1.x * bflo(vv[t].y), g1.y * bfhi(vv[t].y));
            bf16_t* vp = UV + (size_t)(tok0 + t) * NUP + FFN + ch;
            if (!dry) *(u32x2*)vp = o; else asm volatile("" :: "v"(o));
        }
    }
}

__device__ __forceinline__ void final_norm(const Frame& F) {
    const int gw = F.vcu * NWAVES + F.wave, NGW = F.G * NWAVES, lane = F.lane;
    const float* ssq = (const float*)(F.ws + WS_SSQ);
    for (int row = gw; row < ML; row += NGW) {
        const float rs = EpiCommon::rstd_of(ssq, row);
        float* p = F.out + (size_t)row * D;
#pragma unroll
        for (int q = 0; q < 4; ++q) { const int c = 256 * q + 4 * lane; const f32x4 v = *(const f32x4*)(p + c), w = *(const f32x4*)(F.a->in[22] + c); *(f32x4*)(p + c) = v * rs * w; }
    }
}

constexpr int N_PHASES = 25;
#ifdef VGPR_CAP
__attribute__((amdgpu_num_vgpr(VGPR_CAP)))
#endif
__global__ void __launch_bounds__(NTHR, 2) dit_fwd(Args args) {
    extern __shared__ __attribute__((aligned(16))) unsigned char lds[];
    Frame F;
    F.lds = (LAS unsigned char*)lds;
    const int wave0 = __builtin_amdgcn_readfirstlane((int)threadIdx.x >> 6);
    F.tid = threadIdx.x; F.lane = F.tid & 63; F.wave = wave0;
    F.G = gridDim.x; { const int bx = blockIdx.x; F.vcu = (F.G % 8 == 0) ? (bx % 8) * (F.G / 8) + bx / 8 : bx; }
    F.a = &args; F.out = args.out; F.ws = args.ws;
    volatile LAS unsigned* MISC = (volatile LAS unsigned*)(F.lds + LDSCTL_OFF);
    for (int u = F.tid; u < 64; u += NTHR) MISC[u] = 0u;
    __syncthreads();
    const int lo = args.ph_lo, hi = args.ph_hi;
    XcdBarrier bar; bar.bar = (unsigned*)(F.ws + WS_CTL) + CW_BAR; bar.x = 0; bar.st = nullptr;
    if (hi - lo > 1) bar = xcd_barrier_post((unsigned*)(F.ws + WS_CTL) + CW_BAR, MISC + 8, F.tid);
#ifndef ONLY_PHASE
#define ONLY_PHASE -1
#endif
#define PHON(k) (ONLY_PHASE < 0 || ONLY_PHASE == ((k) < 2 ? (k) : ((k) == 24 ? 24 : 2 + ((k) - 2) % 11)))
#define IN(k) (PHON(k) && lo <= (k) && (k) < hi)
#define PHB() do { int ln_ = (int)__builtin_amdgcn_mbcnt_hi(~0u, __builtin_amdgcn_mbcnt_lo(~0u, 0u)); asm volatile("" : "+v"(ln_)); F.lane = ln_; F.wave = wave0; F.tid = wave0 * 64 + ln_; } while (0)
#define REP(t) for (int rep_ = (args.probe_mask >> (t)) & 1; rep_ >= 0; --rep_)
#define DRY (rep_ > 0)
#define SEAM(k) do { if (IN(k) && IN((k) + 1)) { PHB(); xcd_barrier(bar, F.tid); if ((args.probe_mask >> 13) & 1) xcd_barrier(bar, F.tid); } } while (0)
    bf16_t* Wb = (bf16_t*)(F.ws + WS_W);
    bf16_t* XB = (bf16_t*)(F.ws + WS_XB); bf16_t* QV = (bf16_t*)(F.ws + WS_QV);
    float* SSQ = (float*)(F.ws + WS_SSQ); float* CX = (float*)(F.ws + WS_CX);
    const float* MODF = (const float*)(F.ws + WS_MOD);

#define CTX_SUBS(EPI, nN) do { for (int q_ = (int)blockIdx.x; q_ < 2 * (nN) * 8; q_ += F.G) { const int s_ = (q_ & 7) * (2 * (nN)) + (q_ >> 3); \
        const pg8::Unit uu_{ML / 256 + ((s_ >> 3) & 1), s_ >> 4}; pg8::gemm_sub<EPI>(F.lds, F.tid, g, uu_, s_ & 7, E); } } while (0)
#define CTX_SUB_CUS (F.G > 64 ? 64 : 0)
    if (IN(0)) { PHB(); REP(0) { mod_gemv(F); } } SEAM(0);
    if (IN(1)) { PHB(); REP(1) { convert_weights(F, 0, CV_IN); xb_init(F); } } SEAM(1);
#pragma unroll 1
    for (int l = 0; l < DEPTH; ++l) {
        const int pb = 2 + 11 * l;
        const float* modl = MODF + (size_t)l * 3 * NMOD;
        const bool ctx_full = (l == 0);
        const int Mfull = ctx_full ? MT : ML;
        if (IN(pb + 0)) REP(2) { PHB();
            int cx = (int)blockIdx.x; asm volatile("" : "+s"(cx));
            pg8::Gemm g{XB, Wb + WO_IN / 2, MT, 4096, D, D}; pg8::StaticOrder S; S.init(ML, 4096, F.G, cx);
            EpiG1 E{SSQ, (const float*)(F.ws + WS_BIASIN) + (size_t)l * 3 * PIN, QV, (unsigned short*)(F.ws + WS_S2), (unsigned short*)(F.ws + WS_S3)};
            pg8::gemm_phase<EpiG1>(F.lds, F.tid, g, S, E);
            for (int s = F.vcu; s < 2 * 16 * 8; s += F.G) {
                const pg8::Unit uu{ML / 256 + ((s >> 3) & 1), s >> 4}; pg8::gemm_sub<EpiG1>(F.lds, F.tid, g, uu, s & 7, E); }
        } SEAM(pb + 0);
#pragma unroll 1
        for (int sub = 0; sub < 3; ++sub) {
            const int ph = pb + 1 + sub;
            if (IN(ph)) { PHB(); REP(3 + sub) {
                const bool ctx_here = ctx_full && F.G > 32;
                if (sub == 0) hgrn_phase_a(F, l, ctx_here ? F.G - 16 : F.G);
                if (sub == 1) { hgrn_scan(F, DRY);
                    if (rep_ == 0) convert_weights(F, l, l == 0 ? CV_IN2 : CV_DOWN, F.G > 128 ? 128 : 0); }
                const int first = sub == 0 ? 512 + (F.G - 1 - (int)blockIdx.x) : (int)blockIdx.x, last = sub == 0 ? (ctx_here ? 528 : 0) : (sub == 1 ? (ctx_full && !ctx_here ? 528 : 0) : 512);
                unsigned crf[8] = {}, crq[8] = {}, crv[8] = {}; bool cpre = false;
                for (int it = (sub == 1 ? 512 + (F.G - 1 - (int)blockIdx.x) : first); it < last; it += F.G) hgrn_c_item(F, l, it, it + F.G < last ? it + F.G : -1, DRY, crf, crq, crv, cpre);
            } }
            SEAM(ph);
        }
        if (IN(pb + 4)) REP(6) { PHB(); const bool dry = DRY;
            pg8::Gemm g{XB, Wb + WO_IN / 2 + (size_t)4096 * D, Mfull, 5120, D, D}; pg8::StaticOrder S; S.init(Mfull, 5120, F.G, (int)blockIdx.x);
            EpiG2 E{SSQ, (const float*)(F.ws + WS_BIASIN) + (size_t)l * 3 * PIN, QV, (bf16_t*)(F.ws + WS_S2), (bf16_t*)(F.ws + WS_S3), (bf16_t*)(F.ws + WS_ST), dry};
            pg8::gemm_phase<EpiG2>(F.lds, F.tid, g, S, E);
            if (l == 0 && rep_ == 0) convert_weights(F, 0, CV_HG | CV_CV | CV_OUT | CV_DOWN | CV_UP, (MT / 256 * 20) % 256);
        } SEAM(pb + 4);
        unsigned* SPL = (unsigned*)(F.ws + WS_CTL) + CW_SPLIT + l * 2048;
        if (IN(pb + 5)) { PHB(); REP(7) conv1d_phase(F, l, Mfull); PHB(); split_arrive(bar, SPL, F.tid); }
        if (IN(pb + 6)) REP(8) { PHB();
            { pg8::Gemm g{QV, Wb + WO_HG / 2, Mfull, D, D, 2048}; pg8::StaticOrder S; S.init(ML, D, F.G, (int)blockIdx.x);
              EpiY<1> E{(const bf16_t*)(F.ws + WS_S3), XB, nullptr}; pg8::gemm_phase<EpiY<1>>(F.lds, F.tid, g, S, E);
              if (l == 0) CTX_SUBS(EpiY<1>, 4); }
            PHB(); split_wait(bar, SPL, F.tid);
            { pg8::Gemm g{QV + 1024, Wb + WO_CV / 2, Mfull, D, D, 2048}; pg8::StaticOrder S; S.init(ML, D, F.G, (int)blockIdx.x);
              EpiY<2> E{(const bf16_t*)(F.ws + WS_ST), (bf16_t*)(F.ws + WS_S2), XB}; pg8::gemm_phase<EpiY<2>>(F.lds, F.tid, g, S, E);
              if (l == 0) CTX_SUBS(EpiY<2>, 4); }
            if (l == 0 && rep_ == 0) convert_weights(F, 1, CV_IN | CV_IN2, CTX_SUB_CUS);
        } SEAM(pb + 6);
        if (IN(pb + 7)) REP(9) { PHB(); const bool dry = DRY;
            pg8::Gemm g{(const bf16_t*)(F.ws + WS_S2), Wb + WO_OUT / 2, Mfull, D, D, D}; pg8::StaticOrder S; S.init(ML, D, F.G, (int)blockIdx.x);
            EpiRes E{l == 0 ? F.a->in[0] : F.out, l == 0 ? F.a->in[2] : CX, F.out, CX, modl + 2 * D, F.a->in[17] + (size_t)l * D, modl + 4 * D, XB, SSQ, dry};
            pg8::gemm_phase<EpiRes>(F.lds, F.tid, g, S, E);
            if (l == 0) CTX_SUBS(EpiRes, 4);
            if (l == 0 && rep_ == 0) convert_weights(F, 1, CV_HG | CV_CV, CTX_SUB_CUS);
        } SEAM(pb + 7);
        if (IN(pb + 8)) REP(10) { PHB();
            pg8::Gemm g{XB, Wb + WO_UP / 2, Mfull, NUP, D, D}; pg8::StaticOrder S; S.init(Mfull, NUP, F.G, (int)blockIdx.x);
            EpiUp E{SSQ, (const float*)(F.ws + WS_BIASUP) + (size_t)l * 3 * NUP, (bf16_t*)(F.ws + WS_UV)};
            pg8::gemm_phase<EpiUp>(F.lds, F.tid, g, S, E);
            if (l == 0 && rep_ == 0) convert_weights(F, 1, CV_OUT, (MT / 256 * 22) % 256);
        } SEAM(pb + 8);
        if (IN(pb + 9)) { PHB(); REP(11) conv2d_phase(F, l, ctx_full, DRY); } SEAM(pb + 9);
        if (IN(pb + 10)) REP(12) { PHB(); const bool dry = DRY;
            pg8::Gemm g{(const bf16_t*)(F.ws + WS_UV) + FFN, Wb + WO_DOWN / 2, Mfull, D, FFN, NUP}; pg8::StaticOrder S; S.init(ML, D, F.G, (int)blockIdx.x);
            if (l + 1 < DEPTH) {
                EpiRes E{F.out, CX, F.out, CX, modl + 5 * D, F.a->in[6] + (size_t)(l + 1) * D, MODF + (size_t)(l + 1) * 3 * NMOD + 1 * D, XB, SSQ, dry};
                pg8::gemm_phase<EpiRes>(F.lds, F.tid, g, S, E);
                if (l == 0) CTX_SUBS(EpiRes, 4);
                if (rep_ == 0) convert_weights(F, 1, CV_UP, CTX_SUB_CUS);
            } else if (F.G == 256) {
                EpiFinal E{F.out, modl + 5 * D, F.a->in[22], SSQ, (unsigned*)(F.ws + WS_CTL) + CW_FIN};
                pg8::gemm_phase<EpiFinal>(F.lds, F.tid, g, S, E);
            } else {
                EpiRes E{F.out, CX, F.out, CX, modl + 5 * D, nullptr, MODF + 1 * D, XB, SSQ, dry};
                pg8::gemm_phase<EpiRes>(F.lds, F.tid, g, S, E);
            }
        } if (l + 1 < DEPTH || F.G != 256) SEAM(pb + 10);
    }
    if (IN(24) && F.G != 256) { PHB(); final_norm(F); }
#undef IN
#undef SEAM
}

extern "C" void kernel_launch(void* const* d_in, const int* in_sizes, int n_in, void* d_out, int out_size, void* d_ws, size_t ws_size, hipStream_t stream) {
    static int grid = 0;
    if (grid == 0) {
        if (n_in != 23 || out_size != ML * D || ws_size < WS_END + 16 * 65536) { fprintf(stderr, "kernel_launch: unexpected shapes (n_in %d out %d ws %zu)\n", n_in, out_size, ws_size); grid = -1; return; }
        int dev = 0, cus = 0;
        if (hipGetDevice(&dev) != hipSuccess || hipDeviceGetAttribute(&cus, hipDeviceAttributeMultiprocessorCount, dev) != hipSuccess) { grid = -1; return; }
        if (hipFuncSetAttribute((const void*)dit_fwd, hipFuncAttributeMaxDynamicSharedMemorySize, LDS_BYTES) != hipSuccess) { fprintf(stderr, "kernel_launch: hipFuncSetAttribute failed\n"); grid = -1; return; }
        (void)hipGetLastError();
        grid = cus;
    }
    if (grid < 0) return;
    (void)hipMemsetAsync((char*)d_ws + WS_CTL, 0, CTL_ZERO_BYTES, stream);
    Args a{};
    for (int i = 0; i < 23; ++i) a.in[i] = (const float*)d_in[i];
    a.out = (float*)d_out; a.ws = (unsigned char*)d_ws;
#ifdef PROBE_MASK
    a.probe_mask = PROBE_MASK;
#endif
#if MK_N_LAUNCHES == 1
    a.ph_lo = 0; a.ph_hi = N_PHASES;
    hipLaunchKernelGGL(dit_fwd, dim3(grid), dim3(NTHR), LDS_BYTES, stream, a);
#else
    for (int p = 0; p < N_PHASES; ++p) { a.ph_lo = p; a.ph_hi = p + 1; hipLaunchKernelGGL(dit_fwd, dim3(grid), dim3(NTHR), LDS_BYTES, stream, a); }
#endif
}
```

Before: 2.220 ms.

## Store residual stream in fp16, precompute rstd tiles, batch coherent loads, trim dead work

The fp32 residual stream (latent plus context) becomes a single fp16 buffer (XR) that the residual epilogues read and write, and the bf16 normalized activations are staged in the output buffer. This removes the separate context fp32 buffer and halves residual traffic. Other changes are bundled in: rstd values are precomputed into LDS in a GEMM prologue, atomic loads in the bias and mod reductions become batched buffer loads, xb_init is restructured with four-row prefetch, the HGRN2 state update and the unused last-layer context sub-tiles are skipped, and the weight-transpose item order is remapped. Holding the residual in fp16 lowers its precision and risks overflow or accuracy drift.

```diff
diff --git a/kernel.hip b/kernel.hip
--- a/kernel.hip
+++ b/kernel.hip
@@ -42,7 +42,7 @@
 constexpr size_t WO_IN = 0, WO_HG = (size_t)PIN * D * 2, WO_CV = WO_HG + (size_t)D * D * 2, WO_OUT = WO_CV + (size_t)D * D * 2,
                  WO_UP = WO_OUT + (size_t)D * D * 2, WO_DOWN = WO_UP + (size_t)NUP * D * 2, WO_END = WO_DOWN + (size_t)D * FFN * 2;
 static_assert(WO_END <= 41 * MiB, "weights");
-constexpr size_t WS_XB = 52 * MiB;
+constexpr size_t WS_XR = 52 * MiB;
 constexpr size_t WS_BIG = 85 * MiB;
 constexpr size_t WS_QV = WS_BIG;
 constexpr size_t WS_S2 = WS_BIG + 2 * RB;
@@ -70,6 +70,8 @@
 __device__ __forceinline__ float bflo(unsigned w) { return __builtin_bit_cast(float, w << 16); }
 __device__ __forceinline__ float bfhi(unsigned w) { return __builtin_bit_cast(float, w & 0xffff0000u); }
 __device__ __forceinline__ unsigned pkh2(float lo, float hi) { _Float16 a = (_Float16)lo, b = (_Float16)hi; return (unsigned)__builtin_bit_cast(unsigned short, a) | ((unsigned)__builtin_bit_cast(unsigned short, b) << 16); }
+typedef _Float16 f16x2_t __attribute__((ext_vector_type(2)));
+__device__ __forceinline__ f32x2 unpkh2(unsigned w) { return __builtin_convertvector(__builtin_bit_cast(f16x2_t, w), f32x2); }
 __device__ __forceinline__ float sigmoidf_(float x) { return __builtin_amdgcn_rcpf(1.0f + __builtin_amdgcn_exp2f(x * -1.4426950408889634f)); }
 __device__ __forceinline__ float siluf_(float x) { return x * sigmoidf_(x); }
 __device__ __forceinline__ float rsqrtf_(float x) { return __builtin_amdgcn_rsqf(x); }
@@ -96,7 +98,7 @@
 __host__ __device__ __forceinline__ int lds_byte(int r, int c) { const int st = (r >> 4) * 2 + (c >> 5), rr = r & 15, cc = c & 31, ob = rr * 64 + cc * 2; return st * 1024 + (ob ^ (((ob >> 9) & 1) << 5)); }
 __host__ __device__ __forceinline__ void stage_rc(int b, int& R, int& C) { const int st = b / 1024, sb = b % 1024, swz = sb ^ (((sb >> 9) & 1) << 5); R = (st >> 1) * 16 + swz / 64; C = (st & 1) * 32 + (swz % 64) / 2; }
 __host__ __device__ __forceinline__ int perm32(int rho) { const int n = rho >> 4, i = rho & 15; return 8 * (i >> 2) + 4 * n + (i & 3); }
-struct Unit { int pm, pn; };
+struct Unit { int pm, pn, ui; };
 struct Gemm { const bf16_t* A; const bf16_t* Bt; int M, N, K, lda; };
 struct StaticOrder {
     int nM, nN, nwg, G, c;
@@ -169,7 +171,7 @@
             PG8_WAIT_V(8); PG8_WAIT_L(0); PG8_BAR; PG8_MMA(1, 0, At, B0); PG8_MMA(1, 1, At, B1); PG8_BAR; PG8_SCHED;
         }
         if (wr == 0) PG8_BAR;
-        E(acc, cur, 0, wr, wc, fr, fq);
+        { Unit cu = cur; cu.ui = ui; E(acc, cu, 0, wr, wc, fr, fq); }
         if (!has_next) break;
 #pragma unroll
         for (int a = 0; a < 2; ++a)
@@ -372,6 +374,9 @@
     }
     LDS_WAIT(); asm volatile("" ::: "memory");
 }
+__device__ __forceinline__ __amdgpu_buffer_rsrc_t coh_rsrc(const void* p) { return __builtin_amdgcn_make_buffer_rsrc((void*)p, 0, 0x7ffffff0, 0x00020000); }
+__device__ __forceinline__ float coh_load_f32(__amdgpu_buffer_rsrc_t rs, unsigned voff, unsigned soff) { return __builtin_bit_cast(float, (unsigned)__builtin_amdgcn_raw_buffer_load_b32(rs, voff, soff, 16)); }
+__device__ __forceinline__ f32x4 coh_load_f32x4(__amdgpu_buffer_rsrc_t rs, unsigned voff, unsigned soff) { return __builtin_bit_cast(f32x4, __builtin_amdgcn_raw_buffer_load_b128(rs, voff, soff, 16)); }
 __device__ __forceinline__ void bias_finish(unsigned* cnt, const float* biasp, int ldb, int vrow0, float* bias  , int lane) {
     VM_WAIT();
     unsigned old = 0;
@@ -379,10 +384,16 @@
     old = __builtin_amdgcn_readfirstlane(old);
     if ((old & 15u) == 15u) {
         if (lane < 32) {
+            const __amdgpu_buffer_rsrc_t rs = coh_rsrc(biasp);
+            float v[3][16];
+#pragma unroll
+            for (int j = 0; j < 3; ++j)
+#pragma unroll
+                for (int kb = 0; kb < 16; ++kb) v[j][kb] = coh_load_f32(rs, (unsigned)lane * 4u, (unsigned)((kb * 3 + j) * ldb + vrow0) * 4u);
 #pragma unroll
             for (int j = 0; j < 3; ++j) { float s = 0.f;
 #pragma unroll
-                for (int kb = 0; kb < 16; ++kb) s += __hip_atomic_load(biasp + (size_t)(kb * 3 + j) * ldb + vrow0 + lane, RLX_AGENT);
+                for (int kb = 0; kb < 16; ++kb) s += v[j][kb];
                 bias[(size_t)j * ldb + vrow0 + lane] = s; }
         }
     }
@@ -406,12 +417,12 @@
     for (int it = gw; it < total; it += NGW) {
         int r = it;
         if (r < n_in) {
-            const int cb = (r + ((mask & CV_IN) ? 0 : I_IN1)) / 16, kb = r % 16, n0 = cb * 32, v0 = vcol_in(n0);
+            const int ncb = n_in / 16, kb = r / ncb, cb = r % ncb + ((mask & CV_IN) ? 0 : I_IN1 / 16), n0 = cb * 32, v0 = vcol_in(n0);
             transpose_item<true>(F.a->in[7] + (size_t)l * D * PIN, D, PIN, Wb + WO_IN / 2, kb, n0, v0, scr, F.lane, modf + 0 * D  , (float*)(F.ws + WS_BIASP), PIN);
             bias_finish((unsigned*)(F.ws + WS_CTL) + CW_CNT_IN + l * 288 + cb, (const float*)(F.ws + WS_BIASP), PIN, v0, (float*)(F.ws + WS_BIASIN) + (size_t)l * 3 * PIN, F.lane);
             continue; } r -= n_in;
         if (r < n_up) {
-            const int cb = r / 16, kb = r % 16, n0 = cb * 32;
+            const int kb = r / 176, cb = r % 176, n0 = cb * 32;
             transpose_item<true>(F.a->in[18] + (size_t)l * D * NUP, D, NUP, Wb + WO_UP / 2, kb, n0, n0, scr, F.lane, modf + 3 * D  , (float*)(F.ws + WS_BIASP2), NUP);
             bias_finish((unsigned*)(F.ws + WS_CTL) + CW_CNT_UP + l * 176 + cb, (const float*)(F.ws + WS_BIASP2), NUP, n0, (float*)(F.ws + WS_BIASUP) + (size_t)l * 3 * NUP, F.lane);
             continue; } r -= n_up;
@@ -445,10 +456,13 @@
         old = __builtin_amdgcn_readfirstlane(old);
         if ((old & 15u) == 15u) {
             const f32x4 bm = *(const f32x4*)(F.a->in[5] + (size_t)l * NMOD + cg * 256 + lane * 4);
-#pragma unroll
-            for (int j = 0; j < 3; ++j) { f32x4 s = bm;
-                for (int k2 = 0; k2 < 16; ++k2) { const float* p = modp + ((size_t)(l * 16 + k2) * 3 + j) * NMOD + cg * 256 + lane * 4;
-                    f32x4 v; v.x = __hip_atomic_load(p, RLX_AGENT); v.y = __hip_atomic_load(p + 1, RLX_AGENT); v.z = __hip_atomic_load(p + 2, RLX_AGENT); v.w = __hip_atomic_load(p + 3, RLX_AGENT); s += v; }
+            const __amdgpu_buffer_rsrc_t rs = coh_rsrc(modp);
+#pragma unroll
+            for (int j = 0; j < 3; ++j) { f32x4 s = bm; f32x4 v[16];
+#pragma unroll
+                for (int k2 = 0; k2 < 16; ++k2) v[k2] = coh_load_f32x4(rs, (unsigned)lane * 16u, (unsigned)(((l * 16 + k2) * 3 + j) * NMOD + cg * 256) * 4u);
+#pragma unroll
+                for (int k2 = 0; k2 < 16; ++k2) s += v[k2];
                 *(f32x4*)(modf + ((size_t)l * 3 + j) * NMOD + cg * 256 + lane * 4) = s; }
         }
     }
@@ -457,32 +471,44 @@
 __device__ __forceinline__ void xb_init(const Frame& F) {
     const int gw = F.vcu * NWAVES + F.wave, NGW = F.G * NWAVES, lane = F.lane;
     const float* modf = (const float*)(F.ws + WS_MOD);
-    bf16_t* xb = (bf16_t*)(F.ws + WS_XB); float* ssq = (float*)(F.ws + WS_SSQ);
-    f32x4 nx[4];
-    auto load_row = [&](int row) {
-        const float* src = row < ML ? F.a->in[0] + (size_t)row * D : F.a->in[2] + (size_t)(row - ML) * D;
-#pragma unroll
-        for (int q = 0; q < 4; ++q) nx[q] = *(const f32x4*)(src + 256 * q + 4 * lane);
-    };
-    if (gw < MT) load_row(gw);
-    for (int row = gw; row < MT; row += NGW) {
-        const int j = mod_index(row);
-        f32x4 v[4];
-#pragma unroll
-        for (int q = 0; q < 4; ++q) v[q] = nx[q];
-        if (row + NGW < MT) load_row(row + NGW);
-        float s = 0.f;
-#pragma unroll
-        for (int q = 0; q < 4; ++q) {
-            const int c = 256 * q + 4 * lane;
-            s += (v[q].x * v[q].x + v[q].y * v[q].y) + (v[q].z * v[q].z + v[q].w * v[q].w);
-            const f32x4 nw = *(const f32x4*)(F.a->in[6] + c), sc = *(const f32x4*)(modf + (size_t)j * NMOD + D + c);
-            const f32x4 o = v[q] * nw * (sc + 1.0f);
-            u32x2 w; w.x = pk2(o.x, o.y); w.y = pk2(o.z, o.w);
-            *(u32x2*)(xb + (size_t)row * D + c) = w;
-        }
-        s = wave_sum(s);
-        if (lane < 16) ssq[(size_t)row * 16 + lane] = lane == 0 ? s : 0.f;
+    bf16_t* xb = (bf16_t*)F.out; float* ssq = (float*)(F.ws + WS_SSQ);
+    f32x4 pw[3][4];
+#pragma unroll
+    for (int q = 0; q < 4; ++q) {
+        const f32x4 nw = *(const f32x4*)(F.a->in[6] + 256 * q + 4 * lane);
+#pragma unroll
+        for (int j = 0; j < 3; ++j) pw[j][q] = nw * (*(const f32x4*)(modf + (size_t)j * NMOD + D + 256 * q + 4 * lane) + 1.0f);
+    }
+    for (int row0 = gw; row0 < MT; row0 += 4 * NGW) {
+        f32x4 v[4][4];
+#pragma unroll
+        for (int k = 0; k < 4; ++k) {
+            const int row = row0 + k * NGW;
+            if (row < MT) {
+                const float* src = row < ML ? F.a->in[0] + (size_t)row * D : F.a->in[2] + (size_t)(row - ML) * D;
+#pragma unroll
+                for (int q = 0; q < 4; ++q) v[k][q] = *(const f32x4*)(src + 256 * q + 4 * lane);
+            }
+        }
+#pragma unroll
+        for (int k = 0; k < 4; ++k) {
+            const int row = row0 + k * NGW;
+            if (row < MT) {
+                const int j = mod_index(row);
+                float s = 0.f;
+#pragma unroll
+                for (int q = 0; q < 4; ++q) {
+                    const int c = 256 * q + 4 * lane;
+                    s += (v[k][q].x * v[k][q].x + v[k][q].y * v[k][q].y) + (v[k][q].z * v[k][q].z + v[k][q].w * v[k][q].w);
+                    const f32x4 pj = j == 0 ? pw[0][q] : (j == 1 ? pw[1][q] : pw[2][q]);
+                    const f32x4 o = v[k][q] * pj;
+                    u32x2 w; w.x = pk2(o.x, o.y); w.y = pk2(o.z, o.w);
+                    *(u32x2*)(xb + (size_t)row * D + c) = w;
+                }
+                s = wave_sum(s);
+                if (lane < 16) ssq[(size_t)row * 16 + lane] = lane == 0 ? s : 0.f;
+            }
+        }
     }
 }
 
@@ -491,6 +517,22 @@
         const f32x4 a = *(const f32x4*)(ssq + (size_t)row * 16), b = *(const f32x4*)(ssq + (size_t)row * 16 + 4), c = *(const f32x4*)(ssq + (size_t)row * 16 + 8), d = *(const f32x4*)(ssq + (size_t)row * 16 + 12);
         const float s = ((a.x + a.y) + (a.z + a.w)) + ((b.x + b.y) + (b.z + b.w)) + ((c.x + c.y) + (c.z + c.w)) + ((d.x + d.y) + (d.z + d.w));
         return rsqrtf_(s * (1.0f / D) + EPS);
+    }
+    template <class Order>
+    __device__ static __forceinline__ void rstd_prologue(const float* ssq, const Order& S, int tid) {
+        LAS float* rsl = (LAS float*)((LAS unsigned char*)0 + pg8::STAGE_BYTES);
+        const int wv = __builtin_amdgcn_readfirstlane(tid >> 8), r = tid & 255;
+        float rs[4]; bool ok[4];
+#pragma unroll
+        for (int k = 0; k < 4; ++k) { pg8::Unit u; ok[k] = S.next(2 * k + wv, u); rs[k] = ok[k] ? rstd_of(ssq, u.pm * 256 + r) : 0.f; }
+#pragma unroll
+        for (int k = 0; k < 4; ++k) if (ok[k]) rsl[(2 * k + wv) * 256 + r] = rs[k];
+        asm volatile("s_waitcnt lgkmcnt(0)" ::: "memory");
+        __syncthreads();
+    }
+    __device__ static __forceinline__ const LAS float* rstd_slot(const float* ssq, const pg8::Unit& u, int wr, int wc, int fr, int fq) {
+        if (u.ui >= 0) return (LAS float*)((LAS unsigned char*)0 + pg8::STAGE_BYTES) + u.ui * 256 + wr * 64 + fr;
+        return rstd_tile(ssq, u.pm * 256, wr, wc, fr, fq);
     }
     __device__ static __forceinline__ const LAS float* rstd_tile(const float* ssq, int row0, int wr, int wc, int fr, int fq) {
         LAS float* rsl = (LAS float*)((LAS unsigned char*)0 + pg8::STAGE_BYTES);
@@ -508,7 +550,7 @@
     template <int NA, int NM> __device__ __forceinline__ void operator()(const f32x4 (&acc)[NA][2][NM][2], const pg8::Unit& u, int ro, int wr, int wc, int fr, int fq) const {
         const int j = u.pm < 32 ? 0 : (u.pm < 64 ? 1 : 2), type = u.pn >> 2;
         const int colt = u.pn * 256 + wc * 32 + 8 * fq;
-        const LAS float* rsl = EpiCommon::rstd_tile(ssq, u.pm * 256, wr, wc, fr, fq);
+        const LAS float* rsl = EpiCommon::rstd_slot(ssq, u, wr, wc, fr, fq);
         f32x4 bv[2][2];
 #pragma unroll
         for (int bj = 0; bj < 2; ++bj)
@@ -549,7 +591,7 @@
     template <int NA, int NM> __device__ __forceinline__ void operator()(const f32x4 (&acc)[NA][2][NM][2], const pg8::Unit& u, int ro, int wr, int wc, int fr, int fq) const {
         const int j = u.pm < 32 ? 0 : (u.pm < 64 ? 1 : 2);
         const int colt = 4096 + u.pn * 256 + wc * 32 + 8 * fq;
-        const LAS float* rsl = EpiCommon::rstd_tile(ssq, u.pm * 256, wr, wc, fr, fq);
+        const LAS float* rsl = EpiCommon::rstd_slot(ssq, u, wr, wc, fr, fq);
         f32x4 bv[2][2];
 #pragma unroll
         for (int bj = 0; bj < 2; ++bj)
@@ -632,7 +674,7 @@
 };
 struct EpiRes {
     const float* slat; const float* sctx;
-    float* xlat; float* xctx; const float* gate  ; const float* nw  ; const float* nsc  ;
+    bf16_t* xr; const float* gate  ; const float* nw  ; const float* nsc  ;
     bf16_t* xb; float* ssq; bool dry;
     template <int NA, int NM> __device__ __forceinline__ void operator()(const f32x4 (&acc)[NA][2][NM][2], const pg8::Unit& u, int ro, int wr, int wc, int fr, int fq) const {
         const int j = u.pm < 32 ? 0 : (u.pm < 64 ? 1 : 2);
@@ -656,22 +698,29 @@
 #pragma unroll
                 for (int mi = 0; mi < MB; ++mi) {
                     const int row = u.pm * 256 + ro + ai * 128 + wr * 64 + (mp + mi) * 16 + fr;
-                    const float* xs = (row < ML ? slat + (size_t)row * D : sctx + (size_t)(row - ML) * D) + colt;
-#pragma unroll
-                    for (int bj = 0; bj < 2; ++bj) { xv[mi][bj][0] = *(const f32x4*)(xs + bj * 128); xv[mi][bj][1] = *(const f32x4*)(xs + bj * 128 + 4); }
+                    if (slat) {
+                        const float* xs = (row < ML ? slat + (size_t)row * D : sctx + (size_t)(row - ML) * D) + colt;
+#pragma unroll
+                        for (int bj = 0; bj < 2; ++bj) { xv[mi][bj][0] = *(const f32x4*)(xs + bj * 128); xv[mi][bj][1] = *(const f32x4*)(xs + bj * 128 + 4); }
+                    } else {
+#pragma unroll
+                        for (int bj = 0; bj < 2; ++bj) { const u32x4 xw = *(const u32x4*)(xr + (size_t)row * D + colt + bj * 128);
+                            const f32x2 h0 = unpkh2(xw.x), h1 = unpkh2(xw.y), h2 = unpkh2(xw.z), h3 = unpkh2(xw.w);
+                            xv[mi][bj][0] = (f32x4){h0.x, h0.y, h1.x, h1.y}; xv[mi][bj][1] = (f32x4){h2.x, h2.y, h3.x, h3.y}; }
+                    }
                 }
                 asm volatile("" ::: "memory");
 #pragma unroll
                 for (int mi = 0; mi < MB; ++mi) {
                     const int m = mp + mi;
                     const int row = u.pm * 256 + ro + ai * 128 + wr * 64 + m * 16 + fr;
-                    float* xr = (row < ML ? xlat + (size_t)row * D : xctx + (size_t)(row - ML) * D) + colt;
                     float s = 0.f;
 #pragma unroll
                     for (int bj = 0; bj < 2; ++bj) {
                         f32x4 x0 = xv[mi][bj][0], x1 = xv[mi][bj][1];
                         x0 += cs[bj * 2] * acc[ai][bj][m][0]; x1 += cs[bj * 2 + 1] * acc[ai][bj][m][1];
-                        if (!dry) { *(f32x4*)(xr + bj * 128) = x0; *(f32x4*)(xr + bj * 128 + 4) = x1; }
+                        { u32x4 xw; xw.x = pkh2(x0.x, x0.y); xw.y = pkh2(x0.z, x0.w); xw.z = pkh2(x1.x, x1.y); xw.w = pkh2(x1.z, x1.w);
+                          if (!dry) *(u32x4*)(xr + (size_t)row * D + colt + bj * 128) = xw; else asm volatile("" :: "v"(xw)); }
                         s += ((x0.x * x0.x + x0.y * x0.y) + (x0.z * x0.z + x0.w * x0.w)) + ((x1.x * x1.x + x1.y * x1.y) + (x1.z * x1.z + x1.w * x1.w));
                         if (nw) { const f32x4 o0 = x0 * cs[4 + bj * 2], o1 = x1 * cs[4 + bj * 2 + 1];
                             u32x4 w; w.x = pk2(o0.x, o0.y); w.y = pk2(o0.z, o0.w); w.z = pk2(o1.x, o1.y); w.w = pk2(o1.z, o1.w);
@@ -684,7 +733,7 @@
     }
 };
 struct EpiFinal {
-    float* xio; const float* gate  ; const float* fnw; float* ssq; unsigned* cnt  ;
+    const bf16_t* xr; float* xio  ; const float* gate  ; const float* fnw; float* ssq; unsigned* cnt  ;
     __device__ __forceinline__ void operator()(f32x4 (&acc)[2][2][4][2], const pg8::Unit& u, int  , int wr, int wc, int fr, int fq) const {
         const int j = u.pm < 32 ? 0 : 1;
         const int colt = u.pn * 256 + wc * 32 + 8 * fq;
@@ -698,11 +747,13 @@
 #pragma unroll
             for (int m = 0; m < 4; ++m) {
                 const int row = u.pm * 256 + ai * 128 + wr * 64 + m * 16 + fr;
-                const float* xr = xio + (size_t)row * D + colt;
+                const bf16_t* xrp = xr + (size_t)row * D + colt;
                 float sq = 0.f;
 #pragma unroll
                 for (int bj = 0; bj < 2; ++bj) {
-                    const f32x4 x0 = *(const f32x4*)(xr + bj * 128) + gv[bj][0] * acc[ai][bj][m][0], x1 = *(const f32x4*)(xr + bj * 128 + 4) + gv[bj][1] * acc[ai][bj][m][1];
+                    const u32x4 xw = *(const u32x4*)(xrp + bj * 128);
+                    const f32x2 h0 = unpkh2(xw.x), h1 = unpkh2(xw.y), h2 = unpkh2(xw.z), h3 = unpkh2(xw.w);
+                    const f32x4 x0 = (f32x4){h0.x, h0.y, h1.x, h1.y} + gv[bj][0] * acc[ai][bj][m][0], x1 = (f32x4){h2.x, h2.y, h3.x, h3.y} + gv[bj][1] * acc[ai][bj][m][1];
                     acc[ai][bj][m][0] = x0; acc[ai][bj][m][1] = x1;
                     sq += ((x0.x * x0.x + x0.y * x0.y) + (x0.z * x0.z + x0.w * x0.w)) + ((x1.x * x1.x + x1.y * x1.y) + (x1.z * x1.z + x1.w * x1.w));
                 }
@@ -740,7 +791,7 @@
     template <int NA, int NM> __device__ __forceinline__ void operator()(const f32x4 (&acc)[NA][2][NM][2], const pg8::Unit& u, int ro, int wr, int wc, int fr, int fq) const {
         const int j = u.pm < 32 ? 0 : (u.pm < 64 ? 1 : 2);
         const int colt = u.pn * 256 + wc * 32 + 8 * fq;
-        const LAS float* rsl = EpiCommon::rstd_tile(ssq, u.pm * 256, wr, wc, fr, fq);
+        const LAS float* rsl = EpiCommon::rstd_slot(ssq, u, wr, wc, fr, fq);
         f32x4 bv[2][2];
 #pragma unroll
         for (int bj = 0; bj < 2; ++bj)
@@ -780,7 +831,7 @@
     for (int i = 0; i < 8; ++i) dst[i] = (unsigned)__builtin_amdgcn_raw_buffer_load_b32(rs, lane_off_bytes, row0_off_bytes + (unsigned)i * stride_bytes, 0);
 }
 __device__ __forceinline__ f32x2 ex2(f32x2 v) { return (f32x2){__builtin_amdgcn_exp2f(v.x), __builtin_amdgcn_exp2f(v.y)}; }
-__device__ __forceinline__ f32x2 gates8(const unsigned (&rf)[8], f32x2 lb, f32x2 (&gg)[8], unsigned (&kk)[8]) {
+__device__ __forceinline__ f32x2 gates8(const unsigned (&rf)[8], f32x2 lb, f32x2 (&gg)[8], f32x2 (&kk)[8]) {
     const f32x2 oml = 1.0f - lb;
 #pragma unroll
     for (int i = 0; i < 8; ++i) {
@@ -788,13 +839,13 @@
         const f32x2 kv = oml * c;
         f32x2 g = 1.0f - kv; g.x = fmaxf(g.x, GMIN); g.y = fmaxf(g.y, GMIN);
         gg[i] = g;
-        kk[i] = pk2(kv.x, kv.y);
+        kk[i] = kv;
     }
     const f32x2 p0 = (gg[0] * gg[1]) * (gg[2] * gg[3]), p1 = (gg[4] * gg[5]) * (gg[6] * gg[7]);
     return (f32x2){__builtin_amdgcn_logf(p0.x) + __builtin_amdgcn_logf(p1.x), __builtin_amdgcn_logf(p0.y) + __builtin_amdgcn_logf(p1.y)};
 }
 template <int DIR>
-__device__ __forceinline__ void decay8(const Frame& F, f32x2 tot, f32x2 (&gg)[8], f32x2 (&ke)[8], f32x2& cmid, f32x2& cend) {
+__device__ __forceinline__ void decay8(const Frame& F, f32x2 tot, f32x2 (&gg)[8], f32x2 (&ke)[8], f32x2& cmid, f32x2& cend, f32x2 (*ie)[8] = nullptr) {
     LAS f32x2* seg = (LAS f32x2*)(F.lds + O_SEG);
     const int w = F.wave;
     seg[w * 64 + F.lane] = tot;
@@ -810,26 +861,30 @@
     const f32x2 off = DIR == 0 ? before : after, outer = DIR == 0 ? after : before;
     const f32x2 a0 = off - cmid;
     f32x2 e = ex2((f32x2){fminf(a0.x, 100.f), fminf(a0.y, 100.f)}), k = ex2(outer);
+    const f32x2 b0 = -(a0 + tot);
+    f32x2 v = ex2((f32x2){fminf(b0.x, 100.f), fminf(b0.y, 100.f)});
     if (DIR == 0) {
         ke[7] = k;
-#pragma unroll
-        for (int i = 6; i >= 0; --i) { k *= gg[i + 1]; ke[i] = k; }
+        if (ie) (*ie)[7] = v;
+#pragma unroll
+        for (int i = 6; i >= 0; --i) { k *= gg[i + 1]; ke[i] = k; if (ie) { v *= gg[i + 1]; (*ie)[i] = v; } }
 #pragma unroll
         for (int i = 0; i < 8; ++i) { e *= gg[i]; gg[i] = e; }
     } else {
         ke[0] = k;
-#pragma unroll
-        for (int i = 1; i < 8; ++i) { k *= gg[i - 1]; ke[i] = k; }
+        if (ie) (*ie)[0] = v;
+#pragma unroll
+        for (int i = 1; i < 8; ++i) { k *= gg[i - 1]; ke[i] = k; if (ie) { v *= gg[i - 1]; (*ie)[i] = v; } }
 #pragma unroll
         for (int i = 7; i >= 0; --i) { e *= gg[i]; gg[i] = e; }
     }
 }
-__device__ __forceinline__ void write_ke_vt8(const Frame& F, const f32x2 (&kef)[8], const unsigned (&kk)[8], const unsigned (&rv)[8], f32x2 cend) {
+__device__ __forceinline__ void write_ke_vt8(const Frame& F, const f32x2 (&kef)[8], const f32x2 (&kk)[8], const unsigned (&rv)[8], f32x2 cend) {
     LAS unsigned char* L = F.lds;
     const int w = F.wave;
     f32x2 ke[8];
 #pragma unroll
-    for (int i = 0; i < 8; ++i) ke[i] = (f32x2){bflo(kk[i]), bfhi(kk[i])} * kef[i];
+    for (int i = 0; i < 8; ++i) ke[i] = kk[i] * kef[i];
     LAS unsigned char* kp = L + (2 * F.lane) * S64 + w * 16;
     *(LAS u32x4*)(kp + O_KE) = (u32x4){pk2(ke[0].x, ke[1].x), pk2(ke[2].x, ke[3].x), pk2(ke[4].x, ke[5].x), pk2(ke[6].x, ke[7].x)};
     *(LAS u32x4*)(kp + O_KE + S64) = (u32x4){pk2(ke[0].y, ke[1].y), pk2(ke[2].y, ke[3].y), pk2(ke[4].y, ke[5].y), pk2(ke[6].y, ke[7].y)};
@@ -837,15 +892,15 @@
     *(LAS u32x4*)(kp + O_VT + S64) = (u32x4){__builtin_amdgcn_perm(rv[1], rv[0], 0x07060302u), __builtin_amdgcn_perm(rv[3], rv[2], 0x07060302u), __builtin_amdgcn_perm(rv[5], rv[4], 0x07060302u), __builtin_amdgcn_perm(rv[7], rv[6], 0x07060302u)};
     if (w == 0) ((LAS f32x2*)(L + O_CE))[F.lane] = ex2(cend);
 }
-__device__ __forceinline__ void write_qh_kh8(const Frame& F, const f32x2 (&e1v)[8], const unsigned (&kk)[8], const unsigned (&rq)[8], f32x2 cmid) {
+__device__ __forceinline__ void write_qh_kh8(const Frame& F, const f32x2 (&e1v)[8], const f32x2 (&iev)[8], const f32x2 (&kk)[8], const unsigned (&rq)[8], f32x2 cmid) {
     LAS unsigned char* L = F.lds;
     const int w = F.wave;
     LAS unsigned char* tp = L + (8 * w) * S128 + F.lane * 4;
 #pragma unroll
     for (int i = 0; i < 8; ++i) {
         const f32x2 e1 = e1v[i];
-        const f32x2 e2 = {__builtin_amdgcn_rcpf(fmaxf(e1.x, 7.888609e-31f)), __builtin_amdgcn_rcpf(fmaxf(e1.y, 7.888609e-31f))};
-        const f32x2 qh = (f32x2){bflo(rq[i]), bfhi(rq[i])} * e1, kh = (f32x2){bflo(kk[i]), bfhi(kk[i])} * e2;
+        const f32x2 e2 = iev[i];
+        const f32x2 qh = (f32x2){bflo(rq[i]), bfhi(rq[i])} * e1, kh = kk[i] * e2;
         *(LAS unsigned*)(tp + O_QH + i * S128) = pk2(qh.x, qh.y);
         *(LAS unsigned*)(tp + O_KH + i * S128) = pk2(kh.x, kh.y);
     }
@@ -941,7 +996,7 @@
         asm volatile("" : "+s"(rown));
         const __amdgpu_buffer_rsrc_t rsFx = hg::mk_rsrc(Fx);
         const unsigned lofx = (unsigned)(hx * 256 + F.lane * 4);
-        f32x2 lg[8]; unsigned kk[8];
+        f32x2 lg[8]; f32x2 kk[8];
         const f32x2 tot = hg::gates8(rf, lb, lg, kk);
         hg::load8(rf, rsFx, lofx, (unsigned)rown * 2048u, 2048u);
         f32x2 cmid, cend;
@@ -975,14 +1030,22 @@
         const int dir = s & 1;
         const u32x4 c0 = *(const u32x4*)(ST + (size_t)(1024 + s) * 16384 + dp * 128 + 4 * e4);
         f32x4 Sa = {bflo(c0.x), bflo(c0.y), bflo(c0.z), bflo(c0.w)}, Sb = {bfhi(c0.x), bfhi(c0.y), bfhi(c0.z), bfhi(c0.w)};
-#pragma unroll 4
-        for (int jj = 0; jj < 32; ++jj) {
-            const int j = dir == 0 ? jj : 31 - jj, it = s * 32 + j;
-            u32x4* p = (u32x4*)(ST + (size_t)it * 16384 + dp * 128 + 4 * e4);
-            const u32x4 u = *p; const f32x2 dv = *(const f32x2*)(DV + (size_t)it * 128 + 2 * dp);
-            if (!dry) *p = (u32x4){pk2(Sa.x, Sb.x), pk2(Sa.y, Sb.y), pk2(Sa.z, Sb.z), pk2(Sa.w, Sb.w)};
-            Sa = Sa * dv.x + (f32x4){bflo(u.x), bflo(u.y), bflo(u.z), bflo(u.w)};
-            Sb = Sb * dv.y + (f32x4){bfhi(u.x), bfhi(u.y), bfhi(u.z), bfhi(u.w)};
+        unsigned* pb = ST + (size_t)s * 32 * 16384 + dp * 128 + 4 * e4; const float* dvb = DV + (size_t)s * 32 * 128 + 2 * dp;
+        const int j0 = dir == 0 ? 0 : 31, js = dir == 0 ? 1 : -1;
+        u32x4 uq[8]; f32x2 dq[8];
+#pragma unroll
+        for (int k = 0; k < 8; ++k) { const int j = j0 + js * k; uq[k] = *(const u32x4*)(pb + (size_t)j * 16384); dq[k] = *(const f32x2*)(dvb + (size_t)j * 128); }
+#pragma unroll 1
+        for (int jj = 0; jj < 32; jj += 8) {
+#pragma unroll
+            for (int k = 0; k < 8; ++k) {
+                const int j = j0 + js * (jj + k);
+                const u32x4 u = uq[k]; const f32x2 dv = dq[k];
+                if (jj + 8 < 32) { const int jn = j + 8 * js; uq[k] = *(const u32x4*)(pb + (size_t)jn * 16384); dq[k] = *(const f32x2*)(dvb + (size_t)jn * 128); }
+                if (!dry) *(u32x4*)(pb + (size_t)j * 16384) = (u32x4){pk2(Sa.x, Sb.x), pk2(Sa.y, Sb.y), pk2(Sa.z, Sb.z), pk2(Sa.w, Sb.w)};
+                Sa = Sa * dv.x + (f32x4){bflo(u.x), bflo(u.y), bflo(u.z), bflo(u.w)};
+                Sb = Sb * dv.y + (f32x4){bfhi(u.x), bfhi(u.y), bfhi(u.z), bfhi(u.w)};
+            }
         }
     }
 }
@@ -1018,15 +1081,16 @@
         asm volatile("" : "+v"(r), "+v"(hh));
         const __amdgpu_buffer_rsrc_t rsFx = hg::mk_rsrc(Fx);
         const unsigned lofx = (unsigned)(hx * 256 + lane * 4);
-        f32x2 lg[8]; unsigned kk[8];
+        f32x2 lg[8]; f32x2 kk[8];
         const f32x2 tot = hg::gates8(rf, lb, lg, kk);
         hg::load8(rf, rsFx, lofx, (unsigned)rown * 2048u, 2048u);
         f32x2 cmid, cend;
         f32x2 kef[8];
-        hg::decay8<DIR>(F, tot, lg, kef, cmid, cend);
+        f32x2 ief[8];
+        hg::decay8<DIR>(F, tot, lg, kef, cmid, cend, &ief);
         hg::write_ke_vt8(F, kef, kk, rv, cend);
         hg::load8(rv, rsQ, lofx + 2048u, (unsigned)rown * 4096u, 4096u);
-        hg::write_qh_kh8(F, lg, kk, rq, cmid);
+        hg::write_qh_kh8(F, lg, ief, kk, rq, cmid);
         hg::load8(rq, rsQ, lofx, (unsigned)rown * 4096u, 4096u);
         __syncthreads();
         hg::write_st(F, S);
@@ -1080,7 +1144,7 @@
                 o = __builtin_amdgcn_mfma_f32_32x32x16_bf16(a, bb, o, 0, 0, 0);
             }
         }
-        hg::state_update(F, S);
+        if (cc < 3) hg::state_update(F, S);
         unsigned* ofp = ofs + ch * 4096 + F.tid;
         if (DIR == 0) {
 #pragma unroll
@@ -1260,12 +1324,12 @@
 
 __device__ __forceinline__ void final_norm(const Frame& F) {
     const int gw = F.vcu * NWAVES + F.wave, NGW = F.G * NWAVES, lane = F.lane;
-    const float* ssq = (const float*)(F.ws + WS_SSQ);
+    const float* ssq = (const float*)(F.ws + WS_SSQ); const bf16_t* xr = (const bf16_t*)(F.ws + WS_XR);
     for (int row = gw; row < ML; row += NGW) {
         const float rs = EpiCommon::rstd_of(ssq, row);
         float* p = F.out + (size_t)row * D;
 #pragma unroll
-        for (int q = 0; q < 4; ++q) { const int c = 256 * q + 4 * lane; const f32x4 v = *(const f32x4*)(p + c), w = *(const f32x4*)(F.a->in[22] + c); *(f32x4*)(p + c) = v * rs * w; }
+        for (int q = 0; q < 4; ++q) { const int c = 256 * q + 4 * lane; const u32x2 xw = *(const u32x2*)(xr + (size_t)row * D + c); const f32x2 h0 = unpkh2(xw.x), h1 = unpkh2(xw.y); const f32x4 v = {h0.x, h0.y, h1.x, h1.y}, w = *(const f32x4*)(F.a->in[22] + c); *(f32x4*)(p + c) = v * rs * w; }
     }
 }
 
@@ -1297,12 +1361,12 @@
 #define DRY (rep_ > 0)
 #define SEAM(k) do { if (IN(k) && IN((k) + 1)) { PHB(); xcd_barrier(bar, F.tid); if ((args.probe_mask >> 13) & 1) xcd_barrier(bar, F.tid); } } while (0)
     bf16_t* Wb = (bf16_t*)(F.ws + WS_W);
-    bf16_t* XB = (bf16_t*)(F.ws + WS_XB); bf16_t* QV = (bf16_t*)(F.ws + WS_QV);
-    float* SSQ = (float*)(F.ws + WS_SSQ); float* CX = (float*)(F.ws + WS_CX);
+    bf16_t* XB = (bf16_t*)F.out; bf16_t* XR = (bf16_t*)(F.ws + WS_XR); bf16_t* QV = (bf16_t*)(F.ws + WS_QV);
+    float* SSQ = (float*)(F.ws + WS_SSQ);
     const float* MODF = (const float*)(F.ws + WS_MOD);
 
 #define CTX_SUBS(EPI, nN) do { for (int q_ = (int)blockIdx.x; q_ < 2 * (nN) * 8; q_ += F.G) { const int s_ = (q_ & 7) * (2 * (nN)) + (q_ >> 3); \
-        const pg8::Unit uu_{ML / 256 + ((s_ >> 3) & 1), s_ >> 4}; pg8::gemm_sub<EPI>(F.lds, F.tid, g, uu_, s_ & 7, E); } } while (0)
+        const pg8::Unit uu_{ML / 256 + ((s_ >> 3) & 1), s_ >> 4, -1}; pg8::gemm_sub<EPI>(F.lds, F.tid, g, uu_, s_ & 7, E); } } while (0)
 #define CTX_SUB_CUS (F.G > 64 ? 64 : 0)
     if (IN(0)) { PHB(); REP(0) { mod_gemv(F); } } SEAM(0);
     if (IN(1)) { PHB(); REP(1) { convert_weights(F, 0, CV_IN); xb_init(F); } } SEAM(1);
@@ -1316,9 +1380,11 @@
             int cx = (int)blockIdx.x; asm volatile("" : "+s"(cx));
             pg8::Gemm g{XB, Wb + WO_IN / 2, MT, 4096, D, D}; pg8::StaticOrder S; S.init(ML, 4096, F.G, cx);
             EpiG1 E{SSQ, (const float*)(F.ws + WS_BIASIN) + (size_t)l * 3 * PIN, QV, (unsigned short*)(F.ws + WS_S2), (unsigned short*)(F.ws + WS_S3)};
+            EpiCommon::rstd_prologue(SSQ, S, F.tid);
             pg8::gemm_phase<EpiG1>(F.lds, F.tid, g, S, E);
             for (int s = F.vcu; s < 2 * 16 * 8; s += F.G) {
-                const pg8::Unit uu{ML / 256 + ((s >> 3) & 1), s >> 4}; pg8::gemm_sub<EpiG1>(F.lds, F.tid, g, uu, s & 7, E); }
+                if (l + 1 == DEPTH && (s >> 4) < 4) continue;
+                const pg8::Unit uu{ML / 256 + ((s >> 3) & 1), s >> 4, -1}; pg8::gemm_sub<EpiG1>(F.lds, F.tid, g, uu, s & 7, E); }
         } SEAM(pb + 0);
 #pragma unroll 1
         for (int sub = 0; sub < 3; ++sub) {
@@ -1337,6 +1403,7 @@
         if (IN(pb + 4)) REP(6) { PHB(); const bool dry = DRY;
             pg8::Gemm g{XB, Wb + WO_IN / 2 + (size_t)4096 * D, Mfull, 5120, D, D}; pg8::StaticOrder S; S.init(Mfull, 5120, F.G, (int)blockIdx.x);
             EpiG2 E{SSQ, (const float*)(F.ws + WS_BIASIN) + (size_t)l * 3 * PIN, QV, (bf16_t*)(F.ws + WS_S2), (bf16_t*)(F.ws + WS_S3), (bf16_t*)(F.ws + WS_ST), dry};
+            EpiCommon::rstd_prologue(SSQ, S, F.tid);
             pg8::gemm_phase<EpiG2>(F.lds, F.tid, g, S, E);
             if (l == 0 && rep_ == 0) convert_weights(F, 0, CV_HG | CV_CV | CV_OUT | CV_DOWN | CV_UP, (MT / 256 * 20) % 256);
         } SEAM(pb + 4);
@@ -1354,7 +1421,7 @@
         } SEAM(pb + 6);
         if (IN(pb + 7)) REP(9) { PHB(); const bool dry = DRY;
             pg8::Gemm g{(const bf16_t*)(F.ws + WS_S2), Wb + WO_OUT / 2, Mfull, D, D, D}; pg8::StaticOrder S; S.init(ML, D, F.G, (int)blockIdx.x);
-            EpiRes E{l == 0 ? F.a->in[0] : F.out, l == 0 ? F.a->in[2] : CX, F.out, CX, modl + 2 * D, F.a->in[17] + (size_t)l * D, modl + 4 * D, XB, SSQ, dry};
+            EpiRes E{l == 0 ? F.a->in[0] : nullptr, l == 0 ? F.a->in[2] : nullptr, XR, modl + 2 * D, F.a->in[17] + (size_t)l * D, modl + 4 * D, XB, SSQ, dry};
             pg8::gemm_phase<EpiRes>(F.lds, F.tid, g, S, E);
             if (l == 0) CTX_SUBS(EpiRes, 4);
             if (l == 0 && rep_ == 0) convert_weights(F, 1, CV_HG | CV_CV, CTX_SUB_CUS);
@@ -1362,6 +1429,7 @@
         if (IN(pb + 8)) REP(10) { PHB();
             pg8::Gemm g{XB, Wb + WO_UP / 2, Mfull, NUP, D, D}; pg8::StaticOrder S; S.init(Mfull, NUP, F.G, (int)blockIdx.x);
             EpiUp E{SSQ, (const float*)(F.ws + WS_BIASUP) + (size_t)l * 3 * NUP, (bf16_t*)(F.ws + WS_UV)};
+            EpiCommon::rstd_prologue(SSQ, S, F.tid);
             pg8::gemm_phase<EpiUp>(F.lds, F.tid, g, S, E);
             if (l == 0 && rep_ == 0) convert_weights(F, 1, CV_OUT, (MT / 256 * 22) % 256);
         } SEAM(pb + 8);
@@ -1369,15 +1437,15 @@
         if (IN(pb + 10)) REP(12) { PHB(); const bool dry = DRY;
             pg8::Gemm g{(const bf16_t*)(F.ws + WS_UV) + FFN, Wb + WO_DOWN / 2, Mfull, D, FFN, NUP}; pg8::StaticOrder S; S.init(ML, D, F.G, (int)blockIdx.x);
             if (l + 1 < DEPTH) {
-                EpiRes E{F.out, CX, F.out, CX, modl + 5 * D, F.a->in[6] + (size_t)(l + 1) * D, MODF + (size_t)(l + 1) * 3 * NMOD + 1 * D, XB, SSQ, dry};
+                EpiRes E{nullptr, nullptr, XR, modl + 5 * D, F.a->in[6] + (size_t)(l + 1) * D, MODF + (size_t)(l + 1) * 3 * NMOD + 1 * D, XB, SSQ, dry};
                 pg8::gemm_phase<EpiRes>(F.lds, F.tid, g, S, E);
                 if (l == 0) CTX_SUBS(EpiRes, 4);
                 if (rep_ == 0) convert_weights(F, 1, CV_UP, CTX_SUB_CUS);
             } else if (F.G == 256) {
-                EpiFinal E{F.out, modl + 5 * D, F.a->in[22], SSQ, (unsigned*)(F.ws + WS_CTL) + CW_FIN};
+                EpiFinal E{XR, F.out, modl + 5 * D, F.a->in[22], SSQ, (unsigned*)(F.ws + WS_CTL) + CW_FIN};
                 pg8::gemm_phase<EpiFinal>(F.lds, F.tid, g, S, E);
             } else {
-                EpiRes E{F.out, CX, F.out, CX, modl + 5 * D, nullptr, MODF + 1 * D, XB, SSQ, dry};
+                EpiRes E{nullptr, nullptr, XR, modl + 5 * D, nullptr, MODF + 1 * D, XB, SSQ, dry};
                 pg8::gemm_phase<EpiRes>(F.lds, F.tid, g, S, E);
             }
         } if (l + 1 < DEPTH || F.G != 256) SEAM(pb + 10);
```

New measurement: 2.080 ms (median of 2 runs). 1.07x faster.
